# Optimization experiments

Measured on AMD Instinct MI355X. Metric: run time of the kernel, lower is better.

Reference implementation:

```python
"""Hybrid diffusion-backbone trunk: DEPTH=2 layers over latent tokens with a context prefix.

Inputs:
  x      (BATCH, SEQ, D_MODEL)     noisy latent tokens, flattened grid (row = t // GRID_W, col = t % GRID_W)
  c      (BATCH, D_MODEL)          per-sample conditioning vector (timestep + pooled condition)
  ctx    (BATCH, CTX_LEN, D_MODEL) context tokens (un-noised prefix, same trunk weights)
  c_ctx  (D_MODEL,)                learned constant conditioning vector for context tokens
Output:
  (BATCH, SEQ, D_MODEL) latent stream after the two layers.

Layer i (all sub-layers adaLN-modulated, pre-RMSNorm):
  x += 1/2 * gate * SwiGLU_a(mod(x))
  x += gate * Mixer_i(mod(x))   even i: neighbourhood attention heads | sliding-window GQA heads (one projection in, one out)
                                odd  i: dense bidirectional GQA with 2-D axial rotary, swept in 128-query blocks
  x += 1/2 * gate * SwiGLU_b(mod(x))
Context tokens run through the same weights (modulated by c_ctx) and read only context tokens.
"""
import jax, jax.numpy as jnp
from jax import lax

D_MODEL = 2048
BATCH = 1
SEQ = 8192
DEPTH = 2

GRID_W = 64
CTX_LEN = 256
HEAD_DIM = 128
N_HEADS = D_MODEL // HEAD_DIM
NA_HEADS = N_HEADS // 2
NA_WIN_H = 8
NA_WIN_W = 16
SW_HEADS = N_HEADS - NA_HEADS
SW_KV_HEADS = 2
SW_RADIUS = 128
GQA_HEADS = N_HEADS
GQA_KV_HEADS = 4
BLOCK = 128
D_FF = ((8 * D_MODEL // 3 + 255) // 256) * 256
MACARON_WEIGHT = 0.5
ROPE_THETA = 10000.0
EPS = 1e-6
NEG_INF = -1e30
N_MOD = 9
N_EVEN = (DEPTH + 1) // 2
N_ODD = DEPTH // 2
AB_IN = (NA_HEADS + SW_HEADS + 2 * NA_HEADS + 2 * SW_KV_HEADS) * HEAD_DIM
C_IN = (GQA_HEADS + 2 * GQA_KV_HEADS) * HEAD_DIM
ATTN_SCALE = HEAD_DIM ** -0.5


def rms_norm(x, g):
    xf = x.astype(jnp.float32)
    y = xf * lax.rsqrt(jnp.mean(xf * xf, axis=-1, keepdims=True) + EPS)
    return (y * g.astype(jnp.float32)).astype(x.dtype)


def modulate(x, g, shift, scale):
    return rms_norm(x, g) * (1 + scale) + shift


def heads(t, n):
    return t.reshape(t.shape[:-1] + (n, HEAD_DIM))


def swiglu(h, w_gate, w_up, w_down):
    return (jax.nn.silu(h @ w_gate) * (h @ w_up)) @ w_down


def axial_rope_tables(n_tokens):
    t = jnp.arange(n_tokens)
    row = (t // GRID_W).astype(jnp.float32)
    col = (t % GRID_W).astype(jnp.float32)
    axis_dim = HEAD_DIM // 2
    inv = ROPE_THETA ** (-jnp.arange(0, axis_dim, 2, dtype=jnp.float32) / axis_dim)
    ang = jnp.concatenate([row[:, None] * inv, col[:, None] * inv], axis=-1)
    return jnp.cos(ang), jnp.sin(ang)


def apply_rope(x, cos, sin):
    x1, x2 = jnp.split(x.astype(jnp.float32), 2, axis=-1)
    c = cos[None, :, None, :]
    s = sin[None, :, None, :]
    return jnp.concatenate([x1 * c - x2 * s, x1 * s + x2 * c], axis=-1).astype(x.dtype)


def ctx_self_attention(q, k, v, sink=None):
    B, L, Hq, d = q.shape
    Hk = k.shape[2]
    G = Hq // Hk
    qg = q.reshape(B, L, Hk, G, d)
    s = jnp.einsum('blkgd,bmkd->bkglm', qg, k).astype(jnp.float32) * ATTN_SCALE
    if sink is not None:
        sk = jnp.broadcast_to(sink.reshape(Hk, G)[None, :, :, None, None].astype(jnp.float32), s.shape[:-1] + (1,))
        s = jnp.concatenate([s, sk], axis=-1)
    p = jax.nn.softmax(s, axis=-1)[..., :L].astype(v.dtype)
    o = jnp.einsum('bkglm,bmkd->blkgd', p, v)
    return o.reshape(B, L, Hq * d)


def neighbourhood_attention(q, k, v, kc, vc, rel_bias):
    B, S, H, d = q.shape
    rows = S // GRID_W
    wh = min(NA_WIN_H, rows)
    ww = NA_WIN_W
    n_win = wh * ww
    col = jnp.arange(GRID_W)
    cs = jnp.clip(col - ww // 2, 0, GRID_W - ww)
    col_idx = cs[:, None] + jnp.arange(ww)[None, :]
    dc = col_idx - col[:, None]

    def row_block(r):
        rs = jnp.clip(r - wh // 2, 0, rows - wh)
        row_idx = rs + jnp.arange(wh)
        dr = row_idx - r
        tok = (row_idx[None, :, None] * GRID_W + col_idx[:, None, :]).reshape(GRID_W, n_win)
        kw = jnp.take(k, tok, axis=1)
        vw = jnp.take(v, tok, axis=1)
        qr = lax.dynamic_slice_in_dim(q, r * GRID_W, GRID_W, axis=1)
        bias = rel_bias[:, dr[None, :, None] + NA_WIN_H - 1, dc[:, None, :] + NA_WIN_W - 1]
        bias = bias.reshape(H, GRID_W, n_win).astype(jnp.float32)
        s_win = jnp.einsum('bqhd,bqnhd->bhqn', qr, kw).astype(jnp.float32) * ATTN_SCALE + bias[None]
        s_ctx = jnp.einsum('bqhd,bmhd->bhqm', qr, kc).astype(jnp.float32) * ATTN_SCALE
        p = jax.nn.softmax(jnp.concatenate([s_win, s_ctx], axis=-1), axis=-1).astype(v.dtype)
        return (jnp.einsum('bhqn,bqnhd->bqhd', p[..., :n_win], vw)
                + jnp.einsum('bhqm,bmhd->bqhd', p[..., n_win:], vc))

    out = lax.map(row_block, jnp.arange(rows))
    return out.transpose(1, 0, 2, 3, 4).reshape(B, S, H * d)


def sliding_window_attention(q, k, v, kc, vc, sink):
    B, S, Hq, d = q.shape
    Hk = k.shape[2]
    G = Hq // Hk
    L = kc.shape[1]
    nb = S // BLOCK
    pad = ((0, 0), (BLOCK, BLOCK), (0, 0), (0, 0))

    def bands(t):
        tp = jnp.pad(t, pad).reshape(B, nb + 2, BLOCK, Hk, d)
        return jnp.concatenate([tp[:, :-2], tp[:, 1:-1], tp[:, 2:]], axis=2)

    kb = bands(k)
    vb = bands(v)
    qb = q.reshape(B, nb, BLOCK, Hk, G, d)
    s_win = jnp.einsum('bnikgd,bnjkd->bnkgij', qb, kb).astype(jnp.float32) * ATTN_SCALE
    i = jnp.arange(BLOCK)[:, None]
    j = jnp.arange(3 * BLOCK)[None, :]
    rel = j - BLOCK - i
    kpos = jnp.arange(nb)[:, None] * BLOCK - BLOCK + jnp.arange(3 * BLOCK)[None, :]
    valid = (jnp.abs(rel) <= SW_RADIUS)[None] & ((kpos >= 0) & (kpos < S))[:, None, :]
    s_win = jnp.where(valid[None, :, None, None], s_win, NEG_INF)
    s_ctx = jnp.einsum('bnikgd,bmkd->bnkgim', qb, kc).astype(jnp.float32) * ATTN_SCALE
    s_sink = jnp.broadcast_to(sink.reshape(Hk, G)[None, None, :, :, None, None].astype(jnp.float32),
                              s_win.shape[:-1] + (1,))
    p = jax.nn.softmax(jnp.concatenate([s_win, s_ctx, s_sink], axis=-1), axis=-1).astype(v.dtype)
    nw = 3 * BLOCK
    o = (jnp.einsum('bnkgij,bnjkd->bnikgd', p[..., :nw], vb)
         + jnp.einsum('bnkgim,bmkd->bnikgd', p[..., nw:nw + L], vc))
    return o.reshape(B, S, Hq * d)


def dense_block_attention(q, k, v, kc, vc):
    B, S, Hq, d = q.shape
    Hk = k.shape[2]
    G = Hq // Hk
    nb = S // BLOCK
    kk = jnp.concatenate([k, kc], axis=1)
    vv = jnp.concatenate([v, vc], axis=1)
    qb = q.reshape(B, nb, BLOCK, Hk, G, d).transpose(1, 0, 2, 3, 4, 5)

    def blk(qi):
        s = jnp.einsum('bikgd,bjkd->bkgij', qi, kk).astype(jnp.float32) * ATTN_SCALE
        p = jax.nn.softmax(s, axis=-1).astype(vv.dtype)
        return jnp.einsum('bkgij,bjkd->bikgd', p, vv)

    o = lax.map(blk, qb)
    return o.transpose(1, 0, 2, 3, 4, 5).reshape(B, S, Hq * d)


def mixer_na_sw(h, hc, w_in, w_out, na_qg, na_kg, rel_bias, sw_qg, sw_kg, sink, cos, sin, with_ctx):
    qa_d = NA_HEADS * HEAD_DIM
    q_d = qa_d + SW_HEADS * HEAD_DIM
    kva = NA_HEADS * HEAD_DIM
    kvb = SW_KV_HEADS * HEAD_DIM

    def q_split(p):
        qa = rms_norm(heads(p[..., :qa_d], NA_HEADS), na_qg)
        qb = rms_norm(heads(p[..., qa_d:], SW_HEADS), sw_qg)
        return qa, qb

    def kv_split(p):
        ka = rms_norm(heads(p[..., :kva], NA_HEADS), na_kg)
        va = heads(p[..., kva:2 * kva], NA_HEADS)
        kb = rms_norm(heads(p[..., 2 * kva:2 * kva + kvb], SW_KV_HEADS), sw_kg)
        vb = heads(p[..., 2 * kva + kvb:], SW_KV_HEADS)
        return ka, va, kb, vb

    p = h @ w_in
    qa, qb = q_split(p[..., :q_d])
    ka, va, kb, vb = kv_split(p[..., q_d:])
    qb = apply_rope(qb, cos, sin)
    kb = apply_rope(kb, cos, sin)
    ka_c, va_c, kb_c, vb_c = kv_split(hc @ w_in[:, q_d:])
    o_a = neighbourhood_attention(qa, ka, va, ka_c, va_c, rel_bias)
    o_b = sliding_window_attention(qb, kb, vb, kb_c, vb_c, sink)
    out = jnp.concatenate([o_a, o_b], axis=-1) @ w_out
    out_c = None
    if with_ctx:
        qa_c, qb_c = q_split(hc @ w_in[:, :q_d])
        out_c = jnp.concatenate([ctx_self_attention(qa_c, ka_c, va_c),
                                 ctx_self_attention(qb_c, kb_c, vb_c, sink)], axis=-1) @ w_out
    return out, out_c


def mixer_gqa(h, hc, w_in, w_out, q_gain, k_gain, cos, sin, with_ctx):
    qd = GQA_HEADS * HEAD_DIM
    kd = GQA_KV_HEADS * HEAD_DIM
    p = h @ w_in
    q = apply_rope(rms_norm(heads(p[..., :qd], GQA_HEADS), q_gain), cos, sin)
    k = apply_rope(rms_norm(heads(p[..., qd:qd + kd], GQA_KV_HEADS), k_gain), cos, sin)
    v = heads(p[..., qd + kd:], GQA_KV_HEADS)
    pc = hc @ w_in[:, qd:]
    kc = rms_norm(heads(pc[..., :kd], GQA_KV_HEADS), k_gain)
    vc = heads(pc[..., kd:], GQA_KV_HEADS)
    out = dense_block_attention(q, k, v, kc, vc) @ w_out
    out_c = None
    if with_ctx:
        qc = rms_norm(heads(hc @ w_in[:, :qd], GQA_HEADS), q_gain)
        out_c = ctx_self_attention(qc, kc, vc) @ w_out
    return out, out_c


def setup_inputs(seed: int = 0) -> dict:
    key = jax.random.key(seed)
    ks = jax.random.split(key, 24)
    f32 = jnp.float32
    nrm = lambda k, shape, s: jax.random.normal(k, shape, f32) * s
    gain = lambda k, shape: 1.0 + 0.02 * jax.random.normal(k, shape, f32)
    return {
        'x': nrm(ks[0], (BATCH, SEQ, D_MODEL), 1.0),
        'c': nrm(ks[1], (BATCH, D_MODEL), 1.0),
        'ctx': nrm(ks[2], (BATCH, CTX_LEN, D_MODEL), 1.0),
        'c_ctx': nrm(ks[3], (D_MODEL,), 1.0),
        'adaln_w': nrm(ks[4], (DEPTH, D_MODEL, N_MOD * D_MODEL), 0.5 * D_MODEL ** -0.5),
        'adaln_b': nrm(ks[5], (DEPTH, N_MOD * D_MODEL), 0.02),
        'norm_g': gain(ks[6], (DEPTH, 3, D_MODEL)),
        'ffn_w_gate': nrm(ks[7], (DEPTH, 2, D_MODEL, D_FF), D_MODEL ** -0.5),
        'ffn_w_up': nrm(ks[8], (DEPTH, 2, D_MODEL, D_FF), D_MODEL ** -0.5),
        'ffn_w_down': nrm(ks[9], (DEPTH, 2, D_FF, D_MODEL), D_FF ** -0.5),
        'ab_w_in': nrm(ks[10], (N_EVEN, D_MODEL, AB_IN), D_MODEL ** -0.5),
        'ab_w_out': nrm(ks[11], (N_EVEN, N_HEADS * HEAD_DIM, D_MODEL), (N_HEADS * HEAD_DIM) ** -0.5),
        'na_q_gain': gain(ks[12], (N_EVEN, HEAD_DIM)),
        'na_k_gain': gain(ks[13], (N_EVEN, HEAD_DIM)),
        'na_rel_bias': nrm(ks[14], (N_EVEN, NA_HEADS, 2 * NA_WIN_H - 1, 2 * NA_WIN_W - 1), 0.1),
        'sw_q_gain': gain(ks[15], (N_EVEN, HEAD_DIM)),
        'sw_k_gain': gain(ks[16], (N_EVEN, HEAD_DIM)),
        'sw_sink': nrm(ks[17], (N_EVEN, SW_HEADS), 0.5),
        'gqa_w_in': nrm(ks[18], (N_ODD, D_MODEL, C_IN), D_MODEL ** -0.5),
        'gqa_w_out': nrm(ks[19], (N_ODD, GQA_HEADS * HEAD_DIM, D_MODEL), (GQA_HEADS * HEAD_DIM) ** -0.5),
        'gqa_q_gain': gain(ks[20], (N_ODD, HEAD_DIM)),
        'gqa_k_gain': gain(ks[21], (N_ODD, HEAD_DIM)),
    }


def reference(x, c, ctx, c_ctx, adaln_w, adaln_b, norm_g, ffn_w_gate, ffn_w_up, ffn_w_down,
              ab_w_in, ab_w_out, na_q_gain, na_k_gain, na_rel_bias, sw_q_gain, sw_k_gain, sw_sink,
              gqa_w_in, gqa_w_out, gqa_q_gain, gqa_k_gain):
    S = x.shape[1]
    cos, sin = axial_rope_tables(S)
    xc = ctx
    for i in range(DEPTH):
        with_ctx = i < DEPTH - 1
        m = [t[:, None, :] for t in jnp.split(jax.nn.silu(c) @ adaln_w[i] + adaln_b[i], N_MOD, axis=-1)]
        mc = jnp.split(jax.nn.silu(c_ctx) @ adaln_w[i] + adaln_b[i], N_MOD, axis=-1)
        wa = (ffn_w_gate[i, 0], ffn_w_up[i, 0], ffn_w_down[i, 0])
        x = x + MACARON_WEIGHT * m[2] * swiglu(modulate(x, norm_g[i, 0], m[0], m[1]), *wa)
        xc = xc + MACARON_WEIGHT * mc[2] * swiglu(modulate(xc, norm_g[i, 0], mc[0], mc[1]), *wa)
        h = modulate(x, norm_g[i, 1], m[3], m[4])
        hc = modulate(xc, norm_g[i, 1], mc[3], mc[4])
        if i % 2 == 0:
            e = i // 2
            out, out_c = mixer_na_sw(h, hc, ab_w_in[e], ab_w_out[e], na_q_gain[e], na_k_gain[e],
                                     na_rel_bias[e], sw_q_gain[e], sw_k_gain[e], sw_sink[e],
                                     cos, sin, with_ctx)
        else:
            o = i // 2
            out, out_c = mixer_gqa(h, hc, gqa_w_in[o], gqa_w_out[o], gqa_q_gain[o], gqa_k_gain[o],
                                   cos, sin, with_ctx)
        x = x + m[5] * out
        wb = (ffn_w_gate[i, 1], ffn_w_up[i, 1], ffn_w_down[i, 1])
        x = x + MACARON_WEIGHT * m[8] * swiglu(modulate(x, norm_g[i, 2], m[6], m[7]), *wb)
        if with_ctx:
            xc = xc + mc[5] * out_c
            xc = xc + MACARON_WEIGHT * mc[8] * swiglu(modulate(xc, norm_g[i, 2], mc[6], mc[7]), *wb)
    return x
```

## Files before the change

### kernel.hip

```cpp
#include <hip/hip_runtime.h>
#include <hip/hip_cooperative_groups.h>
#include <cstdio>
#include <cstdint>
namespace cg = cooperative_groups;

#ifndef REPMASK
#define REPMASK 0
#endif
#ifndef MK_MULTI
#define MK_MULTI 0
#endif

constexpr int SEQ = 8192, CTXL = 256, MT = SEQ + CTXL, DM = 2048, FF = 5632, NMODV = 9 * DM;
constexpr int AB_IN = 4608, C_IN = 3072, GRIDW = 64;
constexpr float EPS = 1e-6f;
constexpr int NPHASE = 23;
constexpr int NSPLIT_DOWN = 22, NT_SPLIT_DOWN = 4;
constexpr int NSPLIT_OUT = 16, NT_SPLIT_OUT = 2;

constexpr size_t MiB = 1u << 20;
constexpr size_t WS_MOD = 0;
constexpr size_t WS_BAR = 512 * 1024, BAR_BYTES = 16384;
constexpr size_t WS_XC = 1 * MiB;
constexpr size_t WS_PART = 4 * MiB;
constexpr size_t WS_H = 52 * MiB;
constexpr size_t WS_O = 88 * MiB;
constexpr size_t WS_P = 124 * MiB;
constexpr size_t WS_A = 200 * MiB;
constexpr size_t WS_WGU = 292 * MiB;
constexpr size_t WS_WD = 468 * MiB;
constexpr size_t WS_WABIN = 556 * MiB;
constexpr size_t WS_WABOUT = 574 * MiB;
constexpr size_t WS_WGIN = 582 * MiB;
constexpr size_t WS_WGOUT = 594 * MiB;
constexpr size_t WS_END = 602 * MiB;
constexpr size_t WGU_ELEMS = (size_t)2 * FF * DM, WD_ELEMS = (size_t)DM * FF;

constexpr int LDS_BYTES = 143360;
constexpr int MISC_OFF = 135168;

typedef unsigned short bf16_t;
typedef short bf16x8 __attribute__((ext_vector_type(8)));
typedef short s16x4 __attribute__((ext_vector_type(4)));
typedef float f32x4 __attribute__((ext_vector_type(4)));
typedef float f32x2 __attribute__((ext_vector_type(2)));
typedef float f32x16 __attribute__((ext_vector_type(16)));
typedef unsigned u32x4 __attribute__((ext_vector_type(4)));
typedef unsigned u32x2 __attribute__((ext_vector_type(2)));
#define LAS __attribute__((address_space(3)))

__device__ __forceinline__ unsigned cvt_pk_bf16(float lo, float hi) { unsigned r; asm volatile("v_cvt_pk_bf16_f32 %0, %1, %2" : "=v"(r) : "v"(lo), "v"(hi)); return r; }
__device__ __forceinline__ int TID() { int t = threadIdx.x; asm volatile("" : "+v"(t)); return t; }
__device__ __forceinline__ int BID() { int b = blockIdx.x; asm volatile("" : "+s"(b)); return b; }
__device__ __forceinline__ float bf2f(unsigned short b) { return __uint_as_float(((unsigned)b) << 16); }
__device__ __forceinline__ float wave_sum(float v) {
#pragma unroll
    for (int o = 1; o < 64; o <<= 1) v += __shfl_xor(v, o);
    return v;
}

namespace pg8 {
constexpr int BM = 256, BK = 64, HALF = 128, HTB = HALF * BK * 2, STAGE_BYTES = 8 * HTB, NXCD = 8, WGM = 8;
__host__ __device__ __forceinline__ int lds_byte(int r, int c) { const int st = (r >> 4) * 2 + (c >> 5), rr = r & 15, cc = c & 31, ob = rr * 64 + cc * 2; return st * 1024 + (ob ^ (((ob >> 9) & 1) << 5)); }
__host__ __device__ __forceinline__ void stage_rc(int b, int& R, int& C) { const int st = b / 1024, sb = b % 1024, swz = sb ^ (((sb >> 9) & 1) << 5); R = (st >> 1) * 16 + swz / 64; C = (st & 1) * 32 + (swz % 64) / 2; }
__host__ __device__ __forceinline__ int perm32(int rho) { const int n = rho >> 4, i = rho & 15; return 8 * (i >> 2) + 4 * n + (i & 3); }

struct Unit { int pm, pn, k0, nt, split; };
struct Gemm { const bf16_t* A; const bf16_t* Bt; int K; };

struct Sched {
    int nM, nN, nwg, G, c, nt_full, nsplit_units, split_nt, split_pm;
    __device__ __forceinline__ void init(int nM_, int nN_, int K, int G_, int c_, int nsplit, int snt, int spm) {
        nM = nM_; nN = nN_; nwg = nM * nN; G = G_; c = c_; nt_full = K / BK; nsplit_units = nsplit * nN_; split_nt = snt; split_pm = spm; }
    __device__ __forceinline__ bool next(int i, Unit& u) const {
        const long L = (long)i * G + c;
        const bool reg = L < nwg; const int s = reg ? 0 : (int)(L - nwg);
        if (!reg && s >= nsplit_units) return false;
        int wgid = reg ? (int)L : 0; { const int q = nwg / NXCD, r = nwg % NXCD, xcd = wgid % NXCD, off = wgid / NXCD; wgid = (xcd < r ? xcd * (q + 1) : r * (q + 1) + (xcd - r) * q) + off; }
        const int nig = WGM * nN, gid = wgid / nig, fm = gid * WGM, gsz = (nM - fm) < WGM ? (nM - fm) : WGM;
        const int pm_r = fm + ((wgid % nig) % gsz), pn_r = (wgid % nig) / gsz;
        const int pn_s = s % nN, sp_s = s / nN;
        u.pm = __builtin_amdgcn_readfirstlane(reg ? pm_r : split_pm); u.pn = __builtin_amdgcn_readfirstlane(reg ? pn_r : pn_s);
        u.split = __builtin_amdgcn_readfirstlane(reg ? -1 : sp_s); u.k0 = __builtin_amdgcn_readfirstlane(reg ? 0 : sp_s * split_nt); u.nt = __builtin_amdgcn_readfirstlane(reg ? nt_full : split_nt);
        return true;
    }
};

struct EpiBf16 {
    static constexpr bool PERM = true;
    bf16_t* O; int ldc;
    __device__ __forceinline__ void operator()(const f32x4 (&acc)[2][2][4][2], const Unit& u, int wr, int wc, int fr, int fq) const {
        asm volatile("" : "+v"(fr), "+v"(fq));
        const int row0 = u.pm * BM + wr * 64 + fr; const int col0 = u.pn * BM + wc * 32 + 8 * fq;
#pragma unroll
        for (int ai = 0; ai < 2; ++ai)
#pragma unroll
            for (int m = 0; m < 4; ++m) { bf16_t* rowp = O + (size_t)(row0 + ai * HALF + m * 16) * ldc + col0;
#pragma unroll
                for (int bj = 0; bj < 2; ++bj) { const f32x4 v0 = acc[ai][bj][m][0], v1 = acc[ai][bj][m][1];
                    u32x4 w; w.x = cvt_pk_bf16(v0[0], v0[1]); w.y = cvt_pk_bf16(v0[2], v0[3]); w.z = cvt_pk_bf16(v1[0], v1[1]); w.w = cvt_pk_bf16(v1[2], v1[3]);
                    *(u32x4*)(rowp + bj * HALF) = w; } }
    }
};
__device__ __forceinline__ float silu_mul(float g, float u) { const float e = __builtin_amdgcn_exp2f(-g * 1.4426950408889634f); return g * __builtin_amdgcn_rcpf(1.0f + e) * u; }
struct EpiSwiGLU {
    static constexpr bool PERM = true;
    bf16_t* O; int ldc;
    __device__ __forceinline__ void operator()(const f32x4 (&acc)[2][2][4][2], const Unit& u, int wr, int wc, int fr, int fq) const {
        asm volatile("" : "+v"(fr), "+v"(fq));
        const int row0 = u.pm * BM + wr * 64 + fr; const int col0 = u.pn * HALF + wc * 32 + 8 * fq;
#pragma unroll
        for (int ai = 0; ai < 2; ++ai)
#pragma unroll
            for (int m = 0; m < 4; ++m) { bf16_t* rowp = O + (size_t)(row0 + ai * HALF + m * 16) * ldc + col0;
                const f32x4 g0 = acc[ai][0][m][0], g1 = acc[ai][0][m][1], u0 = acc[ai][1][m][0], u1 = acc[ai][1][m][1];
                u32x4 w; w.x = cvt_pk_bf16(silu_mul(g0[0], u0[0]), silu_mul(g0[1], u0[1])); w.y = cvt_pk_bf16(silu_mul(g0[2], u0[2]), silu_mul(g0[3], u0[3]));
                w.z = cvt_pk_bf16(silu_mul(g1[0], u1[0]), silu_mul(g1[1], u1[1])); w.w = cvt_pk_bf16(silu_mul(g1[2], u1[2]), silu_mul(g1[3], u1[3]));
                *(u32x4*)rowp = w; }
    }
};
struct EpiResid {
    static constexpr bool PERM = false;
    const float* Xs; float* X; const float* gate; float coef; float* part;
    __device__ __forceinline__ void operator()(const f32x4 (&acc)[2][2][4][2], const Unit& u, int wr, int wc, int fr, int fq) const {
        asm volatile("" : "+v"(fr), "+v"(fq));
        const int col0 = u.pn * BM + wc * 32 + 4 * fq;
        if (u.split < 0) {
            f32x4 gv[2][2];
#pragma unroll
            for (int bj = 0; bj < 2; ++bj)
#pragma unroll
                for (int n = 0; n < 2; ++n) gv[bj][n] = *(const f32x4*)(gate + col0 + bj * HALF + n * 16) * coef;
#pragma unroll
            for (int ai = 0; ai < 2; ++ai)
#pragma unroll
                for (int m = 0; m < 4; ++m) { const size_t roff = (size_t)(u.pm * BM + ai * HALF + wr * 64 + m * 16 + fr) * DM + col0; float* rowp = X + roff; const float* rows = Xs + roff;
#pragma unroll
                    for (int bj = 0; bj < 2; ++bj)
#pragma unroll
                        for (int n = 0; n < 2; ++n) { *(f32x4*)(rowp + bj * HALF + n * 16) = *(const f32x4*)(rows + bj * HALF + n * 16) + gv[bj][n] * acc[ai][bj][m][n]; }
                    asm volatile("" ::: "memory"); }
        } else {
            float* base = part + (size_t)u.split * 256 * DM;
#pragma unroll
            for (int ai = 0; ai < 2; ++ai)
#pragma unroll
                for (int m = 0; m < 4; ++m) { float* rowp = base + (size_t)(ai * HALF + wr * 64 + m * 16 + fr) * DM + col0;
#pragma unroll
                    for (int bj = 0; bj < 2; ++bj)
#pragma unroll
                        for (int n = 0; n < 2; ++n) *(f32x4*)(rowp + bj * HALF + n * 16) = acc[ai][bj][m][n]; }
        }
    }
};

template <class Epi, bool ALIGN_EPI, bool SP2>
__device__ __forceinline__ void gemm_phase(LAS unsigned char* lds, const Gemm g, const Sched& S, const Epi& E) {
    const int tid = TID(), wid = __builtin_amdgcn_readfirstlane(tid >> 6), lane = tid & 63, wr = wid >> 2, wc = wid & 3, fr = lane & 15, fq = lane >> 4;
    const int K = g.K;
    unsigned voffA[2], voffB[2];
#pragma unroll
    for (int i = 0; i < 2; ++i) { int R, C; stage_rc(tid * 16 + i * 8192, R, C); const int Rb = Epi::PERM ? ((R & ~31) + perm32(R & 31)) : R;
        voffA[i] = (unsigned)(R * K + C) * 2u; voffB[i] = (unsigned)(Rb * K + C) * 2u; }
    const size_t kstep = (size_t)(BK * 2);
    const size_t hstep = (size_t)HALF * K * 2;
    const size_t tstep = 2 * hstep;
    const unsigned ldsw = (unsigned)wid * 1024u;
    const int aoff = lds_byte(wr * 64 + fr, fq * 8), boff = lds_byte(wc * 32 + fr, fq * 8);
#define PG8_SA(b, h) (((b) * 2 + (h)) * HTB)
#define PG8_SB(b, h) ((4 + (b) * 2 + (h)) * HTB)
#define PG8_STAGE(bufoff, gbase, voff) do { _Pragma("unroll") for (int _i = 0; _i < 2; ++_i) \
        __builtin_amdgcn_global_load_lds((const unsigned*)((const char*)(gbase) + (voff)[_i]), (LAS unsigned*)(lds + (bufoff) + ldsw + _i * 8192), 16, 0, 0); } while (0)
#define PG8_LDA(dst, b, h) do { _Pragma("unroll") for (int m = 0; m < 4; ++m) _Pragma("unroll") for (int k = 0; k < 2; ++k) dst[m][k] = *(const LAS bf16x8*)(lds + PG8_SA(b, h) + aoff + m * 2048 + k * 1024); } while (0)
#define PG8_LDB(dst, b, h) do { _Pragma("unroll") for (int n = 0; n < 2; ++n) _Pragma("unroll") for (int k = 0; k < 2; ++k) dst[n][k] = *(const LAS bf16x8*)(lds + PG8_SB(b, h) + boff + n * 2048 + k * 1024); } while (0)
#define PG8_MMA(ai, bj, At, Bt) do { __builtin_amdgcn_s_setprio(1); _Pragma("unroll") for (int m = 0; m < 4; ++m) _Pragma("unroll") for (int n = 0; n < 2; ++n) _Pragma("unroll") for (int k = 0; k < 2; ++k) \
        acc[ai][bj][m][n] = __builtin_amdgcn_mfma_f32_16x16x32_bf16(Bt[n][k], At[m][k], acc[ai][bj][m][n], 0, 0, 0); __builtin_amdgcn_s_setprio(0); } while (0)
#define PG8_WAIT_V(n) asm volatile("s_waitcnt vmcnt(" #n ")" ::: "memory")
#define PG8_WAIT_L(n) asm volatile("s_waitcnt lgkmcnt(" #n ")" ::: "memory")
#define PG8_BAR __builtin_amdgcn_s_barrier()
#define PG8_SCHED __builtin_amdgcn_sched_barrier(0)
    Unit cur, nxt; int ui = 0;
    if (!S.next(0, cur)) return;
    f32x4 acc[2][2][4][2];
#pragma unroll
    for (int a = 0; a < 2; ++a)
#pragma unroll
        for (int b = 0; b < 2; ++b)
#pragma unroll
            for (int m = 0; m < 4; ++m)
#pragma unroll
                for (int n = 0; n < 2; ++n) acc[a][b][m][n] = (f32x4){0.f, 0.f, 0.f, 0.f};
    bf16x8 At[4][2], B0[2][2], B1[2][2];
    const char* cA = (const char*)g.A + (size_t)cur.pm * tstep + (size_t)cur.k0 * kstep; const char* cB = (const char*)g.Bt + (size_t)cur.pn * tstep + (size_t)cur.k0 * kstep;
    if constexpr (SP2) {
        PG8_STAGE(PG8_SB(0, 0), cB, voffB); PG8_STAGE(PG8_SB(0, 1), cB + hstep, voffB); PG8_STAGE(PG8_SA(0, 0), cA, voffA); PG8_STAGE(PG8_SA(0, 1), cA + hstep, voffA);
        if (wr == 1) PG8_BAR;
        PG8_WAIT_V(2); PG8_BAR;
        PG8_STAGE(PG8_SB(1, 0), cB + kstep, voffB); PG8_STAGE(PG8_SA(1, 0), cA + kstep, voffA); PG8_STAGE(PG8_SB(1, 1), cB + hstep + kstep, voffB);
        PG8_WAIT_V(6); PG8_BAR;
    } else {
        PG8_STAGE(PG8_SB(0, 0), cB, voffB); PG8_STAGE(PG8_SA(0, 0), cA, voffA); PG8_STAGE(PG8_SB(0, 1), cB + hstep, voffB); PG8_STAGE(PG8_SA(0, 1), cA + hstep, voffA);
        if (wr == 1) PG8_BAR;
        PG8_WAIT_V(4); PG8_BAR;
        PG8_STAGE(PG8_SB(1, 0), cB + kstep, voffB); PG8_STAGE(PG8_SA(1, 0), cA + kstep, voffA); PG8_STAGE(PG8_SB(1, 1), cB + hstep + kstep, voffB);
        PG8_WAIT_V(6); PG8_BAR;
    }
    for (;;) {
        const bool has_next = S.next(ui + 1, nxt);
        const int nt = cur.nt;
        const char* nA = has_next ? (const char*)g.A + (size_t)nxt.pm * tstep + (size_t)nxt.k0 * kstep : cA; const char* nB = has_next ? (const char*)g.Bt + (size_t)nxt.pn * tstep + (size_t)nxt.k0 * kstep : cB;
        for (int t = 0; t < nt; t += 2) {
            const bool last = (t == nt - 2);
            const char* a1 = cA + (size_t)(t + 1) * kstep;
            const char* a2 = last ? nA : cA + (size_t)(t + 2) * kstep; const char* b2 = last ? nB : cB + (size_t)(t + 2) * kstep;
            const char* a3 = a2 + kstep; const char* b3 = b2 + kstep;
            if constexpr (SP2) {
            PG8_LDB(B0, 0, 0); PG8_LDB(B1, 0, 1); PG8_SCHED; PG8_LDA(At, 0, 0); PG8_STAGE(PG8_SA(1, 1), a1 + hstep, voffA);
            PG8_WAIT_V(8); PG8_WAIT_L(0); PG8_BAR; PG8_MMA(0, 0, At, B0); PG8_MMA(0, 1, At, B1); PG8_BAR; PG8_SCHED;
            PG8_LDA(At, 0, 1); PG8_STAGE(PG8_SB(0, 0), b2, voffB); PG8_STAGE(PG8_SB(0, 1), b2 + hstep, voffB); PG8_STAGE(PG8_SA(0, 0), a2, voffA);
            PG8_WAIT_V(8); PG8_WAIT_L(0); PG8_BAR; PG8_MMA(1, 0, At, B0); PG8_MMA(1, 1, At, B1); PG8_BAR; PG8_SCHED;
            PG8_LDB(B0, 1, 0); PG8_LDB(B1, 1, 1); PG8_SCHED; PG8_LDA(At, 1, 0); PG8_STAGE(PG8_SA(0, 1), a2 + hstep, voffA);
            PG8_WAIT_V(8); PG8_WAIT_L(0); PG8_BAR; PG8_MMA(0, 0, At, B0); PG8_MMA(0, 1, At, B1); PG8_BAR; PG8_SCHED;
            PG8_LDA(At, 1, 1); PG8_STAGE(PG8_SB(1, 0), b3, voffB); PG8_STAGE(PG8_SB(1, 1), b3 + hstep, voffB); PG8_STAGE(PG8_SA(1, 0), a3, voffA);
            PG8_WAIT_V(8); PG8_WAIT_L(0); PG8_BAR; PG8_MMA(1, 0, At, B0); PG8_MMA(1, 1, At, B1); PG8_BAR; PG8_SCHED;
            } else {
            PG8_LDB(B0, 0, 0); PG8_SCHED; PG8_LDA(At, 0, 0); PG8_STAGE(PG8_SA(1, 1), a1 + hstep, voffA);
            PG8_WAIT_L(8); PG8_BAR; PG8_WAIT_L(0); PG8_MMA(0, 0, At, B0); PG8_BAR; PG8_SCHED;
            PG8_LDB(B1, 0, 1); PG8_STAGE(PG8_SB(0, 0), b2, voffB);
            PG8_BAR; PG8_WAIT_L(0); PG8_MMA(0, 1, At, B1); PG8_BAR;
            PG8_LDA(At, 0, 1); PG8_STAGE(PG8_SA(0, 0), a2, voffA);
            PG8_BAR; PG8_WAIT_L(0); PG8_MMA(1, 0, At, B0); PG8_BAR; PG8_SCHED;
            PG8_STAGE(PG8_SB(0, 1), b2 + hstep, voffB);
            PG8_WAIT_V(6); PG8_BAR; PG8_MMA(1, 1, At, B1); PG8_BAR;
            PG8_LDB(B0, 1, 0); PG8_SCHED; PG8_LDA(At, 1, 0); PG8_STAGE(PG8_SA(0, 1), a2 + hstep, voffA);
            PG8_WAIT_L(8); PG8_BAR; PG8_WAIT_L(0); PG8_MMA(0, 0, At, B0); PG8_BAR; PG8_SCHED;
            PG8_LDB(B1, 1, 1); PG8_STAGE(PG8_SB(1, 0), b3, voffB);
            PG8_BAR; PG8_WAIT_L(0); PG8_MMA(0, 1, At, B1); PG8_BAR;
            PG8_LDA(At, 1, 1); PG8_STAGE(PG8_SA(1, 0), a3, voffA);
            PG8_BAR; PG8_WAIT_L(0); PG8_MMA(1, 0, At, B0); PG8_BAR; PG8_SCHED;
            PG8_STAGE(PG8_SB(1, 1), b3 + hstep, voffB);
            PG8_WAIT_V(6); PG8_BAR; PG8_MMA(1, 1, At, B1); PG8_BAR;
            }
        }
        if constexpr (ALIGN_EPI) { if (wr == 0) PG8_BAR; }
        E(acc, cur, wr, wc, fr, fq);
        if (!has_next) break;
#pragma unroll
        for (int a = 0; a < 2; ++a)
#pragma unroll
            for (int b = 0; b < 2; ++b)
#pragma unroll
                for (int m = 0; m < 4; ++m)
#pragma unroll
                    for (int n = 0; n < 2; ++n) acc[a][b][m][n] = (f32x4){0.f, 0.f, 0.f, 0.f};
        cur = nxt; cA = nA; cB = nB; ++ui;
        if constexpr (ALIGN_EPI) { if (wr == 1) PG8_BAR; }
    }
    PG8_WAIT_V(0);
    if constexpr (!ALIGN_EPI) { if (wr == 0) PG8_BAR; }
    PG8_BAR;
#undef PG8_SA
#undef PG8_SB
#undef PG8_STAGE
#undef PG8_LDA
#undef PG8_LDB
#undef PG8_MMA
#undef PG8_WAIT_V
#undef PG8_WAIT_L
#undef PG8_BAR
#undef PG8_SCHED
}
}

namespace att {
constexpr int D = 128, NW = 8, QBLK = 32, KVBLK = 64;
constexpr float SCALE = 0.088388347648318440f;
constexpr float INV_SCALE = 11.313708498984761f;
constexpr float THR = 8.f;
constexpr float NEG = -1e30f;
constexpr size_t SHM_V = KVBLK * D * 2, SHM_K = KVBLK * D * 2, SHM_ATTN = 2 * SHM_V + 2 * SHM_K + NW * 64 * 4;
constexpr int BIAS_OFF = (int)SHM_ATTN;
enum { DENSE = 0, NA = 1, SW = 2 };
#define KSWZ(row, colB) ((row) * 256 + ((colB) ^ (((row) & 7) << 4)))
#define SBAR() __builtin_amdgcn_sched_barrier(0)
__device__ __forceinline__ int crow(int r, int hi) { return (r & 3) + 8 * (r >> 2) + 4 * hi; }

__device__ __forceinline__ void partialSM(f32x16& p0, f32x16& p1, float& m_reg, float& mn, float& alpha) {
  constexpr float C = SCALE * 1.4426950408889634f;
  float pmax = p0[0];
#pragma unroll
  for (int r = 1; r < 16; ++r) pmax = fmaxf(pmax, p0[r]);
#pragma unroll
  for (int r = 0; r < 16; ++r) pmax = fmaxf(pmax, p1[r]);
  { auto rr = __builtin_amdgcn_permlane32_swap(__float_as_uint(pmax), __float_as_uint(pmax), false, false);
    pmax = fmaxf(__uint_as_float(rr[0]), __uint_as_float(rr[1])); }
  if (__builtin_expect(__all(pmax - m_reg <= THR / SCALE), 1)) { mn = m_reg; alpha = 1.f; }
  else { mn = fmaxf(m_reg, pmax); alpha = __builtin_amdgcn_exp2f((m_reg - mn) * C); m_reg = mn; }
  float mnC = -mn * C;
#pragma unroll
  for (int r = 0; r < 16; ++r) p0[r] = fmaf(p0[r], C, mnC);
#pragma unroll
  for (int r = 0; r < 16; ++r) p1[r] = fmaf(p1[r], C, mnC);
#pragma unroll
  for (int r = 0; r < 16; ++r) p0[r] = __builtin_amdgcn_exp2f(p0[r]);
}
__device__ __forceinline__ void finishSM(f32x16& p0, f32x16& p1, float alpha, float& l_reg, bf16x8& pa0, bf16x8& pa1, bf16x8& pa2, bf16x8& pa3) {
#pragma unroll
  for (int r = 0; r < 16; ++r) p1[r] = __builtin_amdgcn_exp2f(p1[r]);
  float ps = 0;
#pragma unroll
  for (int r = 0; r < 16; ++r) ps += p0[r];
#pragma unroll
  for (int r = 0; r < 16; ++r) ps += p1[r];
  { auto rr = __builtin_amdgcn_permlane32_swap(__float_as_uint(ps), __float_as_uint(ps), false, false);
    ps = __uint_as_float(rr[0]) + __uint_as_float(rr[1]); }
  l_reg = l_reg * alpha + ps;
#define PK4(P, BASE, OUT) do { unsigned a0 = cvt_pk_bf16(P[BASE + 0], P[BASE + 1]), a1 = cvt_pk_bf16(P[BASE + 2], P[BASE + 3]);   \
    unsigned b0 = cvt_pk_bf16(P[BASE + 4], P[BASE + 5]), b1 = cvt_pk_bf16(P[BASE + 6], P[BASE + 7]);                              \
    auto r0 = __builtin_amdgcn_permlane32_swap(a0, b0, false, false); auto r1 = __builtin_amdgcn_permlane32_swap(a1, b1, false, false); \
    u32x4 w = {r0[0], r1[0], r0[1], r1[1]}; OUT = *reinterpret_cast<bf16x8*>(&w); } while (0)
  PK4(p0, 0, pa0); PK4(p0, 8, pa1); PK4(p1, 0, pa2); PK4(p1, 8, pa3);
#undef PK4
}
__device__ __forceinline__ void qkt(f32x16& p0, f32x16& p1, const bf16_t* Ks, const bf16x8* qr, int r32, int hi) {
  p0 = f32x16{}; p1 = f32x16{};
#pragma unroll
  for (int d0 = 0; d0 < 8; ++d0) { int cb = (d0 * 16 + hi * 8) * 2;
    bf16x8 b0 = *reinterpret_cast<const bf16x8*>((const char*)Ks + KSWZ(r32, cb));
    bf16x8 b1 = *reinterpret_cast<const bf16x8*>((const char*)Ks + KSWZ(32 + r32, cb));
    p0 = __builtin_amdgcn_mfma_f32_32x32x16_bf16(b0, qr[d0], p0, 0, 0, 0);
    p1 = __builtin_amdgcn_mfma_f32_32x32x16_bf16(b1, qr[d0], p1, 0, 0, 0); }
}
__device__ __forceinline__ int v_st(int k, int c) { const int kk = (k & ~0xC) | ((k & 4) << 1) | ((k & 8) >> 1); return ((kk >> 3) * 4 + (c >> 5)) * 512 + ((kk & 7) * 32 + (c & 31)) * 2; }
__device__ __forceinline__ int v_rd_base(int lane) { return ((lane & 3) << 3) | (((lane >> 2) & 3) << 6) | (((lane >> 4) & 1) << 5) | (((lane >> 5) & 1) << 8); }
constexpr int v_rd_off(int d0, int ks, int half) { return d0 * 512 + ks * 4096 + half * 2048; }
template <int OFF> __device__ __forceinline__ s16x4 tr_read(int vb) {
  s16x4 r; asm volatile("ds_read_b64_tr_b16 %0, %1 offset:%2" : "=&v"(r) : "v"(vb), "i"(OFF) : "memory"); return r;
}
template <int D0> __device__ __forceinline__ void pv_one(f32x16& od, int vb, bf16x8 pa0, bf16x8 pa1, bf16x8 pa2, bf16x8 pa3) {
  const s16x4 l0 = tr_read<v_rd_off(D0, 0, 0)>(vb), h0 = tr_read<v_rd_off(D0, 0, 1)>(vb), l1 = tr_read<v_rd_off(D0, 1, 0)>(vb), h1 = tr_read<v_rd_off(D0, 1, 1)>(vb);
  const s16x4 l2 = tr_read<v_rd_off(D0, 2, 0)>(vb), h2 = tr_read<v_rd_off(D0, 2, 1)>(vb), l3 = tr_read<v_rd_off(D0, 3, 0)>(vb), h3 = tr_read<v_rd_off(D0, 3, 1)>(vb);
  asm volatile("s_waitcnt lgkmcnt(0)" ::: "memory"); SBAR();
#define PK(L, H) (bf16x8){L[0], L[1], L[2], L[3], H[0], H[1], H[2], H[3]}
  od = __builtin_amdgcn_mfma_f32_32x32x16_bf16(pa0, PK(l0, h0), od, 0, 0, 0);
  od = __builtin_amdgcn_mfma_f32_32x32x16_bf16(pa1, PK(l1, h1), od, 0, 0, 0);
  od = __builtin_amdgcn_mfma_f32_32x32x16_bf16(pa2, PK(l2, h2), od, 0, 0, 0);
  od = __builtin_amdgcn_mfma_f32_32x32x16_bf16(pa3, PK(l3, h3), od, 0, 0, 0);
#undef PK
}
__device__ __forceinline__ void pv_d0(f32x16* o, int vb, bf16x8 pa0, bf16x8 pa1, bf16x8 pa2, bf16x8 pa3) {
  pv_one<0>(o[0], vb, pa0, pa1, pa2, pa3); pv_one<1>(o[1], vb, pa0, pa1, pa2, pa3); pv_one<2>(o[2], vb, pa0, pa1, pa2, pa3); pv_one<3>(o[3], vb, pa0, pa1, pa2, pa3);
}

struct UnitP { const bf16_t* Q; const bf16_t* K; const bf16_t* V; bf16_t* O; int ldq, ldk, ldo, NT, base_row, qb; float sink_l2e; };

template <int MODE> __device__ __forceinline__ int tile_row0(const UnitP& u, int t) {
  if (MODE == DENSE) return u.base_row + KVBLK * t;
  if (t < 4) return SEQ + KVBLK * t;
  if (MODE == NA) { int R0 = 4 * u.qb - 4; R0 = R0 < 0 ? 0 : (R0 > 120 ? 120 : R0); int kr = R0 + t - 4; kr = kr > 127 ? 127 : kr; return kr * 64; }
  int k0 = 256 * u.qb - 128 + 64 * (t - 4); k0 = k0 < 0 ? 0 : (k0 > SEQ - 64 ? SEQ - 64 : k0); return k0;
}
template <int MODE> __device__ __forceinline__ void mask_tile(f32x16& p0, f32x16& p1, const UnitP& u, int t, int wid, int r32, int hi, const float* biasL) {
  if (MODE == DENSE) return;
  if (t < 4) return;
  if (MODE == SW) {
    const int kpos0 = 256 * u.qb - 128 + 64 * (t - 4); int qpos = 256 * u.qb + wid * 32 + r32; int hi_ = hi;
    asm volatile("" : "+v"(qpos), "+v"(hi_));
#pragma unroll
    for (int r = 0; r < 16; ++r) { const int k0 = kpos0 + crow(r, hi_), k1 = k0 + 32; const int d0 = k0 - qpos, d1 = k1 - qpos;
      const bool v0 = (k0 >= 0) && (k0 < SEQ) && (d0 <= 128) && (d0 >= -128); const bool v1 = (k1 >= 0) && (k1 < SEQ) && (d1 <= 128) && (d1 >= -128);
      p0[r] = v0 ? p0[r] : NEG; p1[r] = v1 ? p1[r] : NEG; }
  } else {
    int R0 = 4 * u.qb - 4; R0 = R0 < 0 ? 0 : (R0 > 120 ? 120 : R0); const int kr = R0 + t - 4;
    const int rq = 4 * u.qb + (wid >> 1); int rs = rq - 4; rs = rs < 0 ? 0 : (rs > 120 ? 120 : rs);
    const bool rowvalid = (kr >= rs) && (kr < rs + 8);
    if (!rowvalid) {
#pragma unroll
      for (int r = 0; r < 16; ++r) { p0[r] = NEG; p1[r] = NEG; }
      return; }
    int cq = (wid & 1) * 32 + r32; int hi_ = hi;
    asm volatile("" : "+v"(cq), "+v"(hi_));
    int cs = cq - 8; cs = cs < 0 ? 0 : (cs > 48 ? 48 : cs);
    int brow = kr - rq + 7; brow = brow < 0 ? 0 : (brow > 14 ? 14 : brow);
    const float* bl = biasL + brow * 31 + 15 - cq;
#pragma unroll
    for (int r = 0; r < 16; ++r) { const int k0 = crow(r, hi_), k1 = k0 + 32;
      const bool v0 = rowvalid && (k0 >= cs) && (k0 < cs + 16); const bool v1 = rowvalid && (k1 >= cs) && (k1 < cs + 16);
      int i0 = k0 - cq; i0 = i0 < -15 ? -15 : (i0 > 15 ? 15 : i0); int i1 = k1 - cq; i1 = i1 < -15 ? -15 : (i1 > 15 ? 15 : i1);
      const float b0 = bl[cq + i0], b1 = bl[cq + i1];
      p0[r] = v0 ? p0[r] + b0 : NEG; p1[r] = v1 ? p1[r] + b1 : NEG;
      SBAR(); }
  }
}

template <int MODE, int SDEPTH>
__device__ __forceinline__ void attn_unit(const UnitP& u, char* lds) {
  const int tid = TID(), wid = tid >> 6, lane = tid & 63, r32 = lane & 31, hi = lane >> 5;
  bf16_t* V_lds = (bf16_t*)lds; bf16_t* K_lds = (bf16_t*)(lds + 2 * SHM_V);
  float* ws = (float*)(lds + 2 * SHM_V + 2 * SHM_K) + wid * 64; float* li_l = ws; float* al_l = ws + 32;
  const float* biasL = (const float*)(lds + BIAS_OFF);
  const bf16_t* __restrict__ Kh = u.K; const bf16_t* __restrict__ Vh = u.V; const int LDK = u.ldk;
  float m_reg = -1e30f, l_reg = 0; f32x16 o[4] = {}; bf16x8 qr[8];
  const bf16_t* Qw = u.Q + (long)(wid * QBLK + r32) * u.ldq + hi * 8;
#pragma unroll
  for (int d0 = 0; d0 < 8; ++d0) qr[d0] = *reinterpret_cast<const bf16x8*>(Qw + d0 * 16);
  const int vb0 = (int)(uintptr_t)V_lds + v_rd_base(lane);
  struct { bf16x8 vs0, vs1, ks0, ks1; } sr_[SDEPTH];
#define SLOAD(i, k0) do { int t_ = tid; if (MODE != DENSE) asm volatile("" : "+v"(t_)); const int sr = t_ >> 4, sc = (t_ & 15) * 8; \
    const long _r0 = (long)((k0) + sr) * LDK + sc, _r1 = (long)((k0) + 32 + sr) * LDK + sc; \
    sr_[i].vs0 = *reinterpret_cast<const bf16x8*>(&Vh[_r0]); sr_[i].vs1 = *reinterpret_cast<const bf16x8*>(&Vh[_r1]); \
    sr_[i].ks0 = *reinterpret_cast<const bf16x8*>(&Kh[_r0]); sr_[i].ks1 = *reinterpret_cast<const bf16x8*>(&Kh[_r1]); } while (0)
#define SWRITE(b, i) do { int t_ = tid; if (MODE != DENSE) asm volatile("" : "+v"(t_)); const int sr = t_ >> 4, sc = (t_ & 15) * 8, vst0 = v_st(sr, sc), vst1 = v_st(32 + sr, sc); \
    *(bf16x8*)((char*)V_lds + (b) * SHM_V + vst0) = sr_[i].vs0;          \
    *(bf16x8*)((char*)V_lds + (b) * SHM_V + vst1) = sr_[i].vs1; int kc = sc * 2;               \
    *(bf16x8*)((char*)K_lds + (b) * SHM_K + KSWZ(sr, kc)) = sr_[i].ks0;                       \
    *(bf16x8*)((char*)K_lds + (b) * SHM_K + KSWZ(32 + sr, kc)) = sr_[i].ks1; } while (0)
#define SWAIT() do { if constexpr (SDEPTH == 2) asm volatile("s_waitcnt vmcnt(4)" ::: "memory"); else asm volatile("s_waitcnt vmcnt(0)" ::: "memory"); } while (0)
#define RESC(a) do { if (__any((a) < 1.f)) { if (hi == 0) al_l[r32] = (a); asm volatile("s_waitcnt lgkmcnt(0)" ::: "memory"); \
    _Pragma("unroll") for (int d = 0; d < 4; ++d) _Pragma("unroll") for (int r = 0; r < 16; ++r) o[d][r] *= al_l[crow(r, hi)]; } } while (0)
#define ROW0(t) tile_row0<MODE>(u, (t))
  f32x16 pA0, pA1, pB0, pB1; float mnA, mnB, alA, alB; bf16x8 pa0, pa1, pa2, pa3; const int NT = u.NT;
  constexpr int SE = 0, SO = SDEPTH - 1;
  SLOAD(SE, ROW0(0)); asm volatile("s_waitcnt vmcnt(0)" ::: "memory"); SWRITE(0, SE); __syncthreads();
  qkt(pA0, pA1, K_lds, qr, r32, hi); mask_tile<MODE>(pA0, pA1, u, 0, wid, r32, hi, biasL); partialSM(pA0, pA1, m_reg, mnA, alA);
  SLOAD(SO, ROW0(1)); if constexpr (SDEPTH == 2) { if (2 < NT) SLOAD(SE, ROW0(2)); }
  SWAIT(); SWRITE(1, SO); __syncthreads();
  for (int j = 1; j + 1 < NT; j += 2) {
    SBAR(); qkt(pB0, pB1, (bf16_t*)((char*)K_lds + SHM_K), qr, r32, hi);
    finishSM(pA0, pA1, alA, l_reg, pa0, pa1, pa2, pa3); SBAR();
    SLOAD(SO, ROW0(j + SDEPTH)); SBAR();
    pv_d0(o, vb0, pa0, pa1, pa2, pa3); mask_tile<MODE>(pB0, pB1, u, j, wid, r32, hi, biasL); partialSM(pB0, pB1, m_reg, mnB, alB);
    __syncthreads(); SWAIT(); SWRITE(0, SE);
    RESC(alB); __syncthreads();
    SBAR(); qkt(pA0, pA1, K_lds, qr, r32, hi);
    finishSM(pB0, pB1, alB, l_reg, pa0, pa1, pa2, pa3); SBAR();
    if (SDEPTH == 1 || j + 3 < NT) SLOAD(SE, ROW0(j + 1 + SDEPTH)); SBAR();
    pv_d0(o, vb0 + (int)SHM_V, pa0, pa1, pa2, pa3); mask_tile<MODE>(pA0, pA1, u, j + 1, wid, r32, hi, biasL); partialSM(pA0, pA1, m_reg, mnA, alA);
    __syncthreads(); SWAIT(); SWRITE(1, SO);
    RESC(alA); __syncthreads();
  }
  SBAR(); qkt(pB0, pB1, (bf16_t*)((char*)K_lds + SHM_K), qr, r32, hi);
  finishSM(pA0, pA1, alA, l_reg, pa0, pa1, pa2, pa3); SBAR();
  pv_d0(o, vb0, pa0, pa1, pa2, pa3); mask_tile<MODE>(pB0, pB1, u, NT - 1, wid, r32, hi, biasL); partialSM(pB0, pB1, m_reg, mnB, alB);
  __syncthreads(); RESC(alB);
  finishSM(pB0, pB1, alB, l_reg, pa0, pa1, pa2, pa3); SBAR();
  pv_d0(o, vb0 + (int)SHM_V, pa0, pa1, pa2, pa3);
  l_reg += __builtin_amdgcn_exp2f(u.sink_l2e - m_reg * (SCALE * 1.4426950408889634f));
  if (hi == 0) li_l[r32] = l_reg; asm volatile("s_waitcnt lgkmcnt(0)" ::: "memory");
  float rli[16];
#pragma unroll
  for (int r = 0; r < 16; ++r) rli[r] = __builtin_amdgcn_rcpf(li_l[crow(r, hi)]);
  bf16_t* Ow = u.O + (long)(wid * QBLK) * u.ldo;
#pragma unroll
  for (int r = 0; r < 16; ++r) { int orow = crow(r, hi);
#pragma unroll
    for (int d0 = 0; d0 < 4; ++d0) { const float v = o[d0][r] * rli[r]; Ow[(long)orow * u.ldo + d0 * 32 + r32] = (bf16_t)(cvt_pk_bf16(v, v) & 0xffffu); } }
  __syncthreads();
#undef SLOAD
#undef SWRITE
#undef SWAIT
#undef RESC
#undef ROW0
}
#undef KSWZ
#undef SBAR
}

struct Args { const float* in[22]; float* out; unsigned char* ws; int ph_lo, ph_hi; };
enum { I_X = 0, I_C, I_CTX, I_CCTX, I_ADAW, I_ADAB, I_NORMG, I_WG, I_WU, I_WD, I_ABIN, I_ABOUT, I_NAQG, I_NAKG, I_NABIAS, I_SWQG, I_SWKG, I_SINK, I_GIN, I_GOUT, I_GQG, I_GKG };

__device__ __forceinline__ unsigned f2bf(float f) { unsigned u = __builtin_bit_cast(unsigned, f); return (u + 0x7fffu + ((u >> 16) & 1u)) >> 16; }
__device__ __forceinline__ unsigned pk2(float lo, float hi) { return f2bf(lo) | (f2bf(hi) << 16); }
__device__ __forceinline__ void transpose_item(const float* __restrict__ W, int K, int N, bf16_t* WT, int mode, LAS float* scr, int item, int lane) {
    const int nblk = N / 32, kb = item / nblk, nb = item % nblk, k0 = 64 * kb, n0 = 32 * nb;
#pragma unroll 8
    for (int i = 0; i < 32; ++i) { const int kk = 2 * i + (lane >> 5); scr[kk * 33 + (lane & 31)] = W[(size_t)(k0 + kk) * N + n0 + (lane & 31)]; }
    asm volatile("s_waitcnt lgkmcnt(0)" ::: "memory");
    const int c = lane & 7;
    const int rbase = (mode == 0) ? n0 : ((n0 >> 7) * 256 + (n0 & 127) + (mode == 2 ? 128 : 0));
#pragma unroll
    for (int j = 0; j < 4; ++j) { const int n = (lane >> 3) + 8 * j; const LAS float* s = scr + (8 * c) * 33 + n;
        u32x4 o; o.x = pk2(s[0 * 33], s[1 * 33]); o.y = pk2(s[2 * 33], s[3 * 33]); o.z = pk2(s[4 * 33], s[5 * 33]); o.w = pk2(s[6 * 33], s[7 * 33]);
        *(u32x4*)(WT + (size_t)(rbase + n) * K + k0 + 8 * c) = o; }
    asm volatile("s_waitcnt lgkmcnt(0)" ::: "memory");
}
__device__ __forceinline__ void phase0(const Args& a, unsigned char* lds_g, int G) {
    const int tid = TID(), lane = tid & 63, wave = tid >> 6; const int bid = BID();
    float* sc = (float*)lds_g;
    float* red = sc + 4096;
    for (int i = tid; i < DM; i += 512) { const float c = a.in[I_C][i]; sc[i] = c / (1.0f + __expf(-c)); const float cc = a.in[I_CCTX][i]; sc[DM + i] = cc / (1.0f + __expf(-cc)); }
    __syncthreads();
    float* mod = (float*)(a.ws + WS_MOD);
    for (int unit = bid; unit < 256; unit += G) {
        const int layer = unit >> 7, col0 = (unit & 127) * 144;
        f32x4 a1 = {0.f, 0.f, 0.f, 0.f}, a2 = {0.f, 0.f, 0.f, 0.f};
        if (lane < 36) {
            const float* W = a.in[I_ADAW] + (size_t)layer * DM * NMODV + col0 + 4 * lane;
            for (int k = wave * 256; k < wave * 256 + 256; k += 8) {
                f32x4 w[8];
#pragma unroll
                for (int q = 0; q < 8; ++q) w[q] = __builtin_nontemporal_load((const f32x4*)(W + (size_t)(k + q) * NMODV));
#pragma unroll
                for (int q = 0; q < 8; ++q) { a1 += w[q] * sc[k + q]; a2 += w[q] * sc[DM + k + q]; }
            }
#pragma unroll
            for (int e = 0; e < 4; ++e) { red[(wave * 2 + 0) * 144 + 4 * lane + e] = a1[e]; red[(wave * 2 + 1) * 144 + 4 * lane + e] = a2[e]; }
        }
        __syncthreads();
        if (tid < 288) { const int v = tid / 144, j = tid % 144; float s = a.in[I_ADAB][layer * NMODV + col0 + j];
#pragma unroll
            for (int w = 0; w < 8; ++w) s += red[(w * 2 + v) * 144 + j];
            mod[(size_t)(layer * 2 + v) * NMODV + col0 + j] = s; }
        __syncthreads();
    }
    LAS float* scr = (LAS float*)((LAS unsigned char*)lds_g + wave * 16384);
    const int gw = bid * 8 + wave, NGW = G * 8;
    constexpr int I_GU1 = (DM / 64) * (FF / 32);
    constexpr int I_D1 = (FF / 64) * (DM / 32);
    constexpr int I_GU = 8 * I_GU1, I_D = 4 * I_D1, I_ABI = (DM / 64) * (AB_IN / 32), I_SQ = (DM / 64) * (DM / 32), I_GI = (DM / 64) * (C_IN / 32);
    constexpr int NITEMS = I_GU + I_D + I_ABI + I_SQ + I_GI + I_SQ;
    bf16_t* wgu = (bf16_t*)(a.ws + WS_WGU); bf16_t* wd = (bf16_t*)(a.ws + WS_WD);
    for (int it = gw; it < NITEMS; it += NGW) {
        int r = it;
        if (r < I_GU) { const int q = r / I_GU1, lf = q >> 1, gu = q & 1; r -= q * I_GU1;
            transpose_item((gu ? a.in[I_WU] : a.in[I_WG]) + (size_t)lf * DM * FF, DM, FF, wgu + (size_t)lf * WGU_ELEMS, 1 + gu, scr, r, lane); continue; }
        r -= I_GU;
        if (r < I_D) { const int lf = r / I_D1; r -= lf * I_D1; transpose_item(a.in[I_WD] + (size_t)lf * FF * DM, FF, DM, wd + (size_t)lf * WD_ELEMS, 0, scr, r, lane); continue; }
        r -= I_D;
        if (r < I_ABI) { transpose_item(a.in[I_ABIN], DM, AB_IN, (bf16_t*)(a.ws + WS_WABIN), 0, scr, r, lane); continue; }
        r -= I_ABI;
        if (r < I_SQ) { transpose_item(a.in[I_ABOUT], DM, DM, (bf16_t*)(a.ws + WS_WABOUT), 0, scr, r, lane); continue; }
        r -= I_SQ;
        if (r < I_GI) { transpose_item(a.in[I_GIN], DM, C_IN, (bf16_t*)(a.ws + WS_WGIN), 0, scr, r, lane); continue; }
        r -= I_GI;
        transpose_item(a.in[I_GOUT], DM, DM, (bf16_t*)(a.ws + WS_WGOUT), 0, scr, r, lane);
    }
}

__device__ __forceinline__ void modulate_phase(const float* xsrc, float* xcopy, const float* csrc, float* cdst, const float* part, int nsplit, const float* cgate, float ccoef,
                                               const float* g, const float* shift_l, const float* scale_l, const float* shift_c, const float* scale_c, bf16_t* h, int nrows, int G) {
    const int tid = TID(), lane = tid & 63, wave = tid >> 6;
    const int gw = BID() * 8 + wave, NGW = G * 8;
    for (int row = gw; row < nrows; row += NGW) {
        const bool isctx = row >= SEQ;
        f32x4 v[8];
        if (!isctx) {
            const f32x4* xr = (const f32x4*)(xsrc + (size_t)row * DM) + lane;
#pragma unroll
            for (int j = 0; j < 8; ++j) v[j] = xr[64 * j];
            if (xcopy) { f32x4* xo = (f32x4*)(xcopy + (size_t)row * DM) + lane;
#pragma unroll
                for (int j = 0; j < 8; ++j) xo[64 * j] = v[j]; }
        } else {
            const int r = row - SEQ;
            const f32x4* xr = (const f32x4*)(csrc + (size_t)r * DM) + lane;
#pragma unroll
            for (int j = 0; j < 8; ++j) v[j] = xr[64 * j];
            if (nsplit > 0) {
                f32x4 s[8];
#pragma unroll
                for (int j = 0; j < 8; ++j) s[j] = (f32x4){0.f, 0.f, 0.f, 0.f};
                for (int sp = 0; sp < nsplit; ++sp) { const f32x4* pr = (const f32x4*)(part + ((size_t)sp * 256 + r) * DM) + lane;
#pragma unroll
                    for (int j = 0; j < 8; ++j) s[j] += pr[64 * j]; }
#pragma unroll
                for (int j = 0; j < 8; ++j) { const f32x4 gt = *((const f32x4*)cgate + lane + 64 * j); v[j] += ccoef * gt * s[j]; }
            }
            if (cdst) { f32x4* xo = (f32x4*)(cdst + (size_t)r * DM) + lane;
#pragma unroll
                for (int j = 0; j < 8; ++j) xo[64 * j] = v[j]; }
        }
        float ss = 0.f;
#pragma unroll
        for (int j = 0; j < 8; ++j) ss += (v[j].x * v[j].x + v[j].y * v[j].y) + (v[j].z * v[j].z + v[j].w * v[j].w);
        const float rstd = 1.0f / sqrtf(wave_sum(ss) * (1.0f / DM) + EPS);
        const f32x4* sh = (const f32x4*)(isctx ? shift_c : shift_l) + lane; const f32x4* scl = (const f32x4*)(isctx ? scale_c : scale_l) + lane;
        const f32x4* gg = (const f32x4*)g + lane;
        u32x2* ho = (u32x2*)(h + (size_t)row * DM) + lane;
#pragma unroll
        for (int j = 0; j < 8; ++j) { const f32x4 y = (v[j] * rstd) * gg[64 * j]; const f32x4 z = y * (scl[64 * j] + 1.0f) + sh[64 * j];
            u32x2 w; w.x = cvt_pk_bf16(z.x, z.y); w.y = cvt_pk_bf16(z.z, z.w); ho[64 * j] = w; }
    }
}

__device__ __forceinline__ void qknorm_phase(const Args& a, int layer, int G, bf16_t* Pout) {
    const int tid = TID(), lane = tid & 63, wave = tid >> 6, hw = lane >> 5, l5 = lane & 31;
    const int gw = BID() * 8 + wave, NGW = G * 8;
    bf16_t* P = (bf16_t*)(a.ws + WS_P); const int ld = layer == 0 ? AB_IN : C_IN;
    const int npairs = layer == 0 ? 13 : 10;
    const int d0 = 2 * l5, d1 = d0 + 1;
    const float inv0 = exp2f(-(float)(d0 & 31) * (13.287712379549449f / 32.0f)), inv1 = exp2f(-(float)(d1 & 31) * (13.287712379549449f / 32.0f));
    for (int row = gw; row < MT; row += NGW) {
        const bool isctx = row >= SEQ;
        const float pos = (l5 < 16) ? (float)(row >> 6) : (float)(row & 63);
        float c0 = 1.f, s0 = 0.f, c1 = 1.f, s1 = 0.f;
        if (!isctx) { float rv0 = pos * inv0 * 0.15915494309189535f, rv1 = pos * inv1 * 0.15915494309189535f; rv0 -= floorf(rv0); rv1 -= floorf(rv1);
            s0 = __builtin_amdgcn_sinf(rv0); c0 = __builtin_amdgcn_cosf(rv0); s1 = __builtin_amdgcn_sinf(rv1); c1 = __builtin_amdgcn_cosf(rv1); }
        bf16_t* prow = P + (size_t)row * ld; bf16_t* orow = Pout + (size_t)row * ld;
        for (int it = 0; it < npairs; ++it) {
            int slot = 2 * it + hw; const float* gain; bool rope;
            if (layer == 0) { if (slot >= 24) slot += 8;
                if (slot < 8) { gain = a.in[I_NAQG]; rope = false; } else if (slot < 16) { gain = a.in[I_SWQG]; rope = true; }
                else if (slot < 24) { gain = a.in[I_NAKG]; rope = false; } else { gain = a.in[I_SWKG]; rope = true; } }
            else { if (slot < 16) gain = a.in[I_GQG]; else gain = a.in[I_GKG]; rope = true; }
            unsigned* p1 = (unsigned*)(prow + slot * 128 + d0); unsigned* p2 = (unsigned*)(prow + slot * 128 + 64 + d0);
            const unsigned w1 = *p1, w2 = *p2;
            float x10 = __uint_as_float(w1 << 16), x11 = __uint_as_float(w1 & 0xffff0000u), x20 = __uint_as_float(w2 << 16), x21 = __uint_as_float(w2 & 0xffff0000u);
            float ss = x10 * x10 + x11 * x11 + x20 * x20 + x21 * x21;
#pragma unroll
            for (int o = 1; o < 32; o <<= 1) ss += __shfl_xor(ss, o);
            const float rstd = 1.0f / sqrtf(ss * (1.0f / 128.0f) + EPS);
            x10 = x10 * rstd * gain[d0]; x11 = x11 * rstd * gain[d1]; x20 = x20 * rstd * gain[64 + d0]; x21 = x21 * rstd * gain[64 + d1];
            float y10 = x10, y11 = x11, y20 = x20, y21 = x21;
            if (rope && !isctx) { y10 = x10 * c0 - x20 * s0; y20 = x10 * s0 + x20 * c0; y11 = x11 * c1 - x21 * s1; y21 = x11 * s1 + x21 * c1; }
            *(unsigned*)(orow + slot * 128 + d0) = cvt_pk_bf16(y10, y11); *(unsigned*)(orow + slot * 128 + 64 + d0) = cvt_pk_bf16(y20, y21);
        }
    }
}

__device__ __forceinline__ void attn_phase0(const Args& a, unsigned char* lds_g, int G) {
    bf16_t* P = (bf16_t*)(a.ws + WS_P); bf16_t* O = (bf16_t*)(a.ws + WS_O);
    float* biasL = (float*)(lds_g + att::BIAS_OFF);
    const int tid0 = TID();
    for (int un = BID(); un < 528; un += G) {
        att::UnitP u; u.ldq = AB_IN; u.ldk = AB_IN; u.ldo = DM; u.sink_l2e = -INFINITY;
        if (un < 256) {
            const int h = un & 7, qb = un >> 3;
            for (int i = tid0; i < 465; i += 512) biasL[i] = a.in[I_NABIAS][h * 465 + i] * att::INV_SCALE;
            __syncthreads();
            u.Q = P + (size_t)(256 * qb) * AB_IN + h * 128; u.K = P + (16 + h) * 128; u.V = P + (24 + h) * 128; u.O = O + (size_t)(256 * qb) * DM + h * 128;
            u.NT = 16; u.base_row = 0; u.qb = qb;
            att::attn_unit<att::NA, 1>(u, (char*)lds_g);
        } else if (un < 512) {
            const int hq = (un - 256) & 7, qb = (un - 256) >> 3, kvh = hq >> 2;
            u.Q = P + (size_t)(256 * qb) * AB_IN + (8 + hq) * 128; u.K = P + (32 + kvh) * 128; u.V = P + (34 + kvh) * 128; u.O = O + (size_t)(256 * qb) * DM + (8 + hq) * 128;
            u.NT = 12; u.base_row = 0; u.qb = qb; u.sink_l2e = a.in[I_SINK][hq] * 1.4426950408889634f;
            att::attn_unit<att::SW, 1>(u, (char*)lds_g);
        } else {
            const int hh = un - 512;
            u.Q = P + (size_t)SEQ * AB_IN + hh * 128; u.O = O + (size_t)SEQ * DM + hh * 128;
            const bool nah = hh < 8; const int hq = nah ? 0 : hh - 8, kvh = hq >> 2;
            const int kslot = nah ? 16 + hh : 32 + kvh, vslot = nah ? 24 + hh : 34 + kvh;
            u.K = P + kslot * 128; u.V = P + vslot * 128;
            const float sk = a.in[I_SINK][hq] * 1.4426950408889634f; u.sink_l2e = nah ? -INFINITY : sk;
            u.NT = 4; u.base_row = SEQ; u.qb = 0;
            att::attn_unit<att::DENSE, 2>(u, (char*)lds_g);
        }
    }
}
__device__ __forceinline__ void attn_phase1(const Args& a, unsigned char* lds_g, int G) {
    bf16_t* P = (bf16_t*)(a.ws + WS_P); bf16_t* O = (bf16_t*)(a.ws + WS_O);
    const int bid = BID();
    for (int i = 0;; ++i) {
        int un;
        if ((G & 7) == 0) { const int x = bid & 7, j = (bid >> 3) + i * (G >> 3); if (j >= 64) break; un = x * 64 + j; }
        else { un = bid + i * G; if (un >= 512) break; }
        const int h = un >> 5, qb = un & 31, kvh = h >> 2;
        att::UnitP u; u.ldq = C_IN; u.ldk = C_IN; u.ldo = DM; u.sink_l2e = -INFINITY;
        u.Q = P + (size_t)(256 * qb) * C_IN + h * 128; u.K = P + (16 + kvh) * 128; u.V = P + (20 + kvh) * 128; u.O = O + (size_t)(256 * qb) * DM + h * 128;
        u.NT = MT / 64; u.base_row = 0; u.qb = qb;
        att::attn_unit<att::DENSE, 2>(u, (char*)lds_g);
    }
}

#define XB_TMO      128
#define XB_XCNT(j)  (256  + 64 * (j))
#define XB_XSUB(j)  (1280 + 64 * (j))
#define XB_XGEN(j)  (2304 + 64 * (j))
#define XB_TOP      3328
#define XB_TOPGEN   3392
#define XCD_BAR_WORDS 3456
#define XB_SPIN_CAP (1u << 18)
__device__ __forceinline__ unsigned xb_ld(unsigned* p)              { return __hip_atomic_load(p, __ATOMIC_RELAXED, __HIP_MEMORY_SCOPE_AGENT); }
__device__ __forceinline__ unsigned xb_add(unsigned* p, unsigned v) { return __hip_atomic_fetch_add(p, v, __ATOMIC_RELAXED, __HIP_MEMORY_SCOPE_AGENT); }
__device__ __forceinline__ unsigned xb_xcc_id() { return (unsigned)__builtin_amdgcn_s_getreg((3 << 11) | 20) & 0xFu; }
#define XB_SPIN(cond, bar) do { unsigned _sp = 0; while (cond) { __builtin_amdgcn_s_sleep(1); \
    if ((++_sp & 255u) == 0u) { if (xb_ld(&(bar)[XB_TMO])) break; if (_sp > XB_SPIN_CAP) { atomicAdd(&(bar)[XB_TMO], 1u); break; } } } } while (0)
struct XcdBarrier { unsigned* bar; unsigned x; volatile LAS unsigned* st; };
__device__ __forceinline__ XcdBarrier xcd_barrier_post(unsigned* bar, volatile LAS unsigned* st) {
    XcdBarrier b; b.bar = bar; b.x = xb_xcc_id(); b.st = st;
    if (threadIdx.x == 0) (void)xb_add(&bar[XB_XCNT(b.x)], 1u);
    return b;
}
__device__ __forceinline__ void xcd_barrier_complete(unsigned* bar, unsigned x, unsigned& nloc, unsigned& nx) {
    const unsigned G = gridDim.x * gridDim.y * gridDim.z;
    unsigned sum, cnt, mine, sp = 0u;
    for (;;) {
        sum = 0u; cnt = 0u; mine = 0u;
#pragma unroll
        for (unsigned j = 0; j < 16; ++j) { const unsigned c = xb_ld(&bar[XB_XCNT(j)]); sum += c; cnt += (c > 0u) ? 1u : 0u; mine = (j == x) ? c : mine; }
        if (sum == G) break;
        __builtin_amdgcn_s_sleep(1);
        if ((++sp & 255u) == 0u) { if (xb_ld(&bar[XB_TMO])) break; if (sp > XB_SPIN_CAP) { atomicAdd(&bar[XB_TMO], 1u); break; } }
    }
    nloc = mine > 0u ? mine : 1u; nx = cnt > 0u ? cnt : 1u;
}
__device__ __forceinline__ void xcd_barrier(const XcdBarrier& b) {
    asm volatile("s_waitcnt vmcnt(0)" ::: "memory");
    __syncthreads();
    if (threadIdx.x == 0) {
        unsigned* bar = b.bar;
        __builtin_amdgcn_s_waitcnt(0);
        unsigned nloc = b.st[0], nx = b.st[1];
        if (nloc == 0u) { xcd_barrier_complete(bar, b.x, nloc, nx); b.st[0] = nloc; b.st[1] = nx; }
        const unsigned old = xb_add(&bar[XB_XSUB(b.x)], 1u);
        const unsigned gen = old / nloc;
        if (old + 1u == (gen + 1u) * nloc) {
            __builtin_amdgcn_fence(__ATOMIC_RELEASE, "agent");
            asm volatile("s_waitcnt vmcnt(0)" ::: "memory");
            const unsigned og = xb_add(&bar[XB_TOP], 1u);
            const unsigned tg = og / nx;
            if (og + 1u == (tg + 1u) * nx) xb_add(&bar[XB_TOPGEN], 1u);
            else XB_SPIN(xb_ld(&bar[XB_TOPGEN]) == tg, bar);
            __builtin_amdgcn_fence(__ATOMIC_ACQUIRE, "agent");
            xb_add(&bar[XB_XGEN(b.x)], 1u);
            asm volatile("s_waitcnt vmcnt(0)" ::: "memory");
        } else {
            XB_SPIN(xb_ld(&bar[XB_XGEN(b.x)]) == gen, bar);
            __builtin_amdgcn_fence(__ATOMIC_ACQUIRE, "agent");
            asm volatile("s_waitcnt vmcnt(0)" ::: "memory");
        }
    }
    __syncthreads();
}

__global__ void __launch_bounds__(512, 2) mk_fwd(Args a) {
    extern __shared__ __attribute__((aligned(16))) unsigned char lds[];
    cg::grid_group grid = cg::this_grid();
    const int G = gridDim.x;
    LAS unsigned char* lds3 = (LAS unsigned char*)lds;
    volatile LAS unsigned* misc = (volatile LAS unsigned*)(lds3 + MISC_OFF);
    if (threadIdx.x < 2) misc[threadIdx.x] = 0u;
    __syncthreads();
    XcdBarrier bar = xcd_barrier_post((unsigned*)(a.ws + WS_BAR), misc);
    float* mod = (float*)(a.ws + WS_MOD);
    float* xc = (float*)(a.ws + WS_XC); float* part = (float*)(a.ws + WS_PART);
    bf16_t* H = (bf16_t*)(a.ws + WS_H); bf16_t* O = (bf16_t*)(a.ws + WS_O); bf16_t* P = (bf16_t*)(a.ws + WS_P); bf16_t* A = (bf16_t*)(a.ws + WS_A);
    for (int ph = a.ph_lo; ph < a.ph_hi; ++ph) {
        if (ph == 0) { phase0(a, lds, G); if (REPMASK & 1) { __syncthreads(); phase0(a, lds, G); } }
        else {
            const int layer = (ph - 1) / 11, sub = (ph - 1) % 11;
            const float* mL = mod + (size_t)(layer * 2 + 0) * NMODV; const float* mC = mod + (size_t)(layer * 2 + 1) * NMODV;
            const bool with_ctx = layer == 0;
            if (sub == 0 || sub == 3 || sub == 8) {
                const int k = sub == 0 ? 0 : (sub == 3 ? 1 : 2);
                const bool first = (ph == 1);
                const float* xsrc = (ph <= 3) ? a.in[I_X] : a.out; float* xcopy = nullptr;
                const float* csrc = first ? a.in[I_CTX] : xc;
                const bool upd_prev = (sub == 0 && layer == 1);
                const int nsplit = (upd_prev || sub == 3) ? NSPLIT_DOWN : ((sub == 8) ? NSPLIT_OUT : 0);
                const float* cgate = upd_prev ? (mod + (size_t)(0 * 2 + 1) * NMODV + 8 * DM) : (sub == 3 ? mC + 2 * DM : mC + 5 * DM);
                const float ccoef = (sub == 8) ? 1.0f : 0.5f;
                const int nrows = (sub == 8 && !with_ctx) ? SEQ : MT;
                modulate_phase(xsrc, xcopy, csrc, xc, part, nsplit, cgate, ccoef, a.in[I_NORMG] + (size_t)(layer * 3 + k) * DM,
                               mL + (3 * k) * DM, mL + (3 * k + 1) * DM, mC + (3 * k) * DM, mC + (3 * k + 1) * DM, H, nrows, G);
                if (REPMASK & 64) modulate_phase(xsrc, nullptr, xc, nullptr, part, 0, cgate, ccoef, a.in[I_NORMG] + (size_t)(layer * 3 + k) * DM,
                               mL + (3 * k) * DM, mL + (3 * k + 1) * DM, mC + (3 * k) * DM, mC + (3 * k + 1) * DM, H, nrows, G);
            } else if (sub == 1 || sub == 9) {
                const int f = sub == 1 ? 0 : 1; const int nM = (f == 1 && !with_ctx) ? SEQ / 256 : MT / 256;
                pg8::Gemm g{H, (const bf16_t*)(a.ws + WS_WGU) + (size_t)(layer * 2 + f) * WGU_ELEMS, DM};
                pg8::Sched S; S.init(nM, 2 * FF / 256, DM, G, BID(), 0, 0, 0);
                pg8::EpiSwiGLU E{A, FF};
                pg8::gemm_phase<pg8::EpiSwiGLU, true, true>(lds3, g, S, E);
                if (REPMASK & 2) pg8::gemm_phase<pg8::EpiSwiGLU, true, true>(lds3, g, S, E);
            } else if (sub == 2 || sub == 10) {
                const int f = sub == 2 ? 0 : 1; const bool ctxrows = !(f == 1 && !with_ctx);
                pg8::Gemm g{A, (const bf16_t*)(a.ws + WS_WD) + (size_t)(layer * 2 + f) * WD_ELEMS, FF};
                pg8::Sched S; S.init(SEQ / 256, DM / 256, FF, G, BID(), ctxrows ? NSPLIT_DOWN : 0, NT_SPLIT_DOWN, SEQ / 256);
                pg8::EpiResid E{(ph == 3) ? a.in[I_X] : (const float*)a.out, a.out, mL + (f == 0 ? 2 : 8) * DM, 0.5f, part};
                pg8::gemm_phase<pg8::EpiResid, true, true>(lds3, g, S, E);
                if (REPMASK & 256) { pg8::EpiResid E2{(const float*)P, (float*)P, mL + (f == 0 ? 2 : 8) * DM, 0.5f, part}; pg8::gemm_phase<pg8::EpiResid, true, true>(lds3, g, S, E2); }
            } else if (sub == 4) {
                const int N = layer == 0 ? AB_IN : C_IN;
                pg8::Gemm g{H, (const bf16_t*)(a.ws + (layer == 0 ? WS_WABIN : WS_WGIN)), DM};
                pg8::Sched S; S.init(MT / 256, N / 256, DM, G, BID(), 0, 0, 0);
                pg8::EpiBf16 E{P, N};
                pg8::gemm_phase<pg8::EpiBf16, true, true>(lds3, g, S, E);
                if (REPMASK & 16) pg8::gemm_phase<pg8::EpiBf16, true, true>(lds3, g, S, E);
            } else if (sub == 5) { qknorm_phase(a, layer, G, P); if (REPMASK & 128) qknorm_phase(a, layer, G, A); }
            else if (sub == 6) { if (layer == 0) { attn_phase0(a, lds, G); if (REPMASK & 32) attn_phase0(a, lds, G); } else { attn_phase1(a, lds, G); if (REPMASK & 4) attn_phase1(a, lds, G); } }
            else if (sub == 7) {
                pg8::Gemm g{O, (const bf16_t*)(a.ws + (layer == 0 ? WS_WABOUT : WS_WGOUT)), DM};
                pg8::Sched S; S.init(SEQ / 256, DM / 256, DM, G, BID(), with_ctx ? NSPLIT_OUT : 0, NT_SPLIT_OUT, SEQ / 256);
                pg8::EpiResid E{a.out, a.out, mL + 5 * DM, 1.0f, part};
                pg8::gemm_phase<pg8::EpiResid, true, true>(lds3, g, S, E);
                if (REPMASK & 512) { pg8::EpiResid E2{(const float*)A, (float*)A, mL + 5 * DM, 1.0f, part}; pg8::gemm_phase<pg8::EpiResid, true, true>(lds3, g, S, E2); }
            }
        }
        if (ph + 1 < a.ph_hi) {
            if (a.ph_lo < 0) grid.sync(); else xcd_barrier(bar);
            if (REPMASK & 8) xcd_barrier(bar); }
    }
}

extern "C" void kernel_launch(void* const* d_in, const int* in_sizes, int n_in, void* d_out, int out_size, void* d_ws, size_t ws_size, hipStream_t stream) {
    static int grid = 0;
    if (grid == 0) {
        if (n_in != 22 || out_size != SEQ * DM || ws_size < WS_END) { fprintf(stderr, "kernel_launch: unexpected shapes (n_in %d out %d ws %zu)\n", n_in, out_size, ws_size); grid = -1; return; }
        int dev = 0, cus = 0, per_cu = 0;
        hipGetDevice(&dev); hipDeviceGetAttribute(&cus, hipDeviceAttributeMultiprocessorCount, dev);
        if (hipFuncSetAttribute((const void*)mk_fwd, hipFuncAttributeMaxDynamicSharedMemorySize, LDS_BYTES) != hipSuccess) { fprintf(stderr, "kernel_launch: hipFuncSetAttribute failed\n"); grid = -1; return; }
        if (hipOccupancyMaxActiveBlocksPerMultiprocessor(&per_cu, (const void*)mk_fwd, 512, LDS_BYTES) != hipSuccess || per_cu < 1) { fprintf(stderr, "kernel_launch: occupancy query gave %d\n", per_cu); per_cu = 1; }
        (void)hipGetLastError();
        grid = cus * per_cu;
        if (grid > 256) grid = 256;
    }
    if (grid < 0) return;
    if (hipMemsetAsync((char*)d_ws + WS_BAR, 0, BAR_BYTES, stream) != hipSuccess) { fprintf(stderr, "kernel_launch: memset failed\n"); return; }
    Args a{};
    for (int i = 0; i < 22; ++i) a.in[i] = (const float*)d_in[i];
    a.out = (float*)d_out; a.ws = (unsigned char*)d_ws;
#if MK_MULTI
    for (int p = 0; p < NPHASE; ++p) { a.ph_lo = p; a.ph_hi = p + 1; hipLaunchKernelGGL(mk_fwd, dim3(grid), dim3(512), LDS_BYTES, stream, a); }
#else
    a.ph_lo = 0; a.ph_hi = NPHASE;
    void* args[] = {&a};
    hipError_t e = hipLaunchCooperativeKernel((const void*)mk_fwd, dim3(grid), dim3(512), args, LDS_BYTES, stream);
    if (e != hipSuccess) fprintf(stderr, "cooperative launch failed: %s (grid %d)\n", hipGetErrorString(e), grid);
#endif
}
```

Baseline: 3.915 ms.

## Fuse QK RMSNorm and axial RoPE into the input-projection GEMM epilogue

Removes the separate qknorm phase and its grid barrier. Per-head RMS norm, gain and 2-D rotary are applied inside the in-projection GEMM epilogue. B rows are permuted so each wave holds the rotary pair columns (d, d+64), and row sums of squares are exchanged through a new LDS region. Kernel arguments are also read straight from the kernarg segment instead of the Args struct. This saves a full read and write of the projection buffer plus one phase sync, at the cost of extra epilogue work and an LDS barrier per tile.

After: 3.806 ms. 1.03x faster.

```diff
diff --git a/kernel.hip b/kernel.hip
--- a/kernel.hip
+++ b/kernel.hip
@@ -14,7 +14,7 @@
 constexpr int SEQ = 8192, CTXL = 256, MT = SEQ + CTXL, DM = 2048, FF = 5632, NMODV = 9 * DM;
 constexpr int AB_IN = 4608, C_IN = 3072, GRIDW = 64;
 constexpr float EPS = 1e-6f;
-constexpr int NPHASE = 23;
+constexpr int NPHASE = 21;
 constexpr int NSPLIT_DOWN = 22, NT_SPLIT_DOWN = 4;
 constexpr int NSPLIT_OUT = 16, NT_SPLIT_OUT = 2;
 
@@ -37,7 +37,8 @@
 constexpr size_t WGU_ELEMS = (size_t)2 * FF * DM, WD_ELEMS = (size_t)DM * FF;
 
 constexpr int LDS_BYTES = 143360;
-constexpr int MISC_OFF = 135168;
+constexpr int XCH_OFF = 131072;
+constexpr int MISC_OFF = 141312;
 
 typedef unsigned short bf16_t;
 typedef short bf16x8 __attribute__((ext_vector_type(8)));
@@ -65,6 +66,7 @@
 __host__ __device__ __forceinline__ void stage_rc(int b, int& R, int& C) { const int st = b / 1024, sb = b % 1024, swz = sb ^ (((sb >> 9) & 1) << 5); R = (st >> 1) * 16 + swz / 64; C = (st & 1) * 32 + (swz % 64) / 2; }
 __host__ __device__ __forceinline__ int perm32(int rho) { const int n = rho >> 4, i = rho & 15; return 8 * (i >> 2) + 4 * n + (i & 3); }
 
+__host__ __device__ __forceinline__ int permrope(int s) { return 64 * ((s >> 4) & 1) + 16 * (s >> 5) + (s & 15); }
 struct Unit { int pm, pn, k0, nt, split; };
 struct Gemm { const bf16_t* A; const bf16_t* Bt; int K; };
 
@@ -86,25 +88,9 @@
     }
 };
 
-struct EpiBf16 {
-    static constexpr bool PERM = true;
-    bf16_t* O; int ldc;
-    __device__ __forceinline__ void operator()(const f32x4 (&acc)[2][2][4][2], const Unit& u, int wr, int wc, int fr, int fq) const {
-        asm volatile("" : "+v"(fr), "+v"(fq));
-        const int row0 = u.pm * BM + wr * 64 + fr; const int col0 = u.pn * BM + wc * 32 + 8 * fq;
-#pragma unroll
-        for (int ai = 0; ai < 2; ++ai)
-#pragma unroll
-            for (int m = 0; m < 4; ++m) { bf16_t* rowp = O + (size_t)(row0 + ai * HALF + m * 16) * ldc + col0;
-#pragma unroll
-                for (int bj = 0; bj < 2; ++bj) { const f32x4 v0 = acc[ai][bj][m][0], v1 = acc[ai][bj][m][1];
-                    u32x4 w; w.x = cvt_pk_bf16(v0[0], v0[1]); w.y = cvt_pk_bf16(v0[2], v0[3]); w.z = cvt_pk_bf16(v1[0], v1[1]); w.w = cvt_pk_bf16(v1[2], v1[3]);
-                    *(u32x4*)(rowp + bj * HALF) = w; } }
-    }
-};
 __device__ __forceinline__ float silu_mul(float g, float u) { const float e = __builtin_amdgcn_exp2f(-g * 1.4426950408889634f); return g * __builtin_amdgcn_rcpf(1.0f + e) * u; }
 struct EpiSwiGLU {
-    static constexpr bool PERM = true;
+    static constexpr int PERM = 1;
     bf16_t* O; int ldc;
     __device__ __forceinline__ void operator()(const f32x4 (&acc)[2][2][4][2], const Unit& u, int wr, int wc, int fr, int fq) const {
         asm volatile("" : "+v"(fr), "+v"(fq));
@@ -120,7 +106,7 @@
     }
 };
 struct EpiResid {
-    static constexpr bool PERM = false;
+    static constexpr int PERM = 0;
     const float* Xs; float* X; const float* gate; float coef; float* part;
     __device__ __forceinline__ void operator()(const f32x4 (&acc)[2][2][4][2], const Unit& u, int wr, int wc, int fr, int fq) const {
         asm volatile("" : "+v"(fr), "+v"(fq));
@@ -154,13 +140,79 @@
     }
 };
 
+struct EpiQK {
+    static constexpr int PERM = 2;
+    bf16_t* O; int ldc; int layer; const float* g0; const float* g1; const float* g2; const float* g3; LAS float* xch;
+    __device__ __forceinline__ void operator()(const f32x4 (&acc)[2][2][4][2], const Unit& u, int wr, int wc, int fr, int fq) const {
+        asm volatile("" : "+v"(fr), "+v"(fq));
+        const int pn = u.pn;
+        const float* const q0 = g0; const float* const q1 = g1; const float* const q2 = g2; const float* const q3 = g3; const int lay = layer;
+        const int kind0 = (pn < 4) ? 1 : ((pn < 8) ? 2 : ((pn < 12) ? 1 : ((pn == 16) ? 2 : 0))), kind1 = (pn < 10) ? 2 : 0;
+        const float* const gain0 = (pn < 4) ? q0 : ((pn < 8) ? q1 : ((pn < 12) ? q2 : q3)); const float* const gain1 = (pn < 8) ? q0 : q1;
+        const int kind = lay == 0 ? kind0 : kind1; const float* const gain = lay == 0 ? gain0 : gain1;
+        const bool latent = u.pm < SEQ / 256;
+        const int dl = 16 * wc + 4 * fq;
+        bf16_t* obase = O + (size_t)(u.pm * BM + wr * 64 + fr) * ldc + pn * BM + dl;
+        if (kind == 0) {
+#pragma unroll
+            for (int ai = 0; ai < 2; ++ai)
+#pragma unroll
+                for (int m = 0; m < 4; ++m)
+#pragma unroll
+                    for (int bj = 0; bj < 2; ++bj) { bf16_t* p = obase + (size_t)(ai * HALF + m * 16) * ldc + bj * HALF; const f32x4 x1 = acc[ai][bj][m][0], x2 = acc[ai][bj][m][1];
+                        u32x2 w1, w2; w1.x = cvt_pk_bf16(x1[0], x1[1]); w1.y = cvt_pk_bf16(x1[2], x1[3]); w2.x = cvt_pk_bf16(x2[0], x2[1]); w2.y = cvt_pk_bf16(x2[2], x2[3]);
+                        *(u32x2*)p = w1; *(u32x2*)(p + 64) = w2; }
+            return;
+        }
+        LAS float* xr = xch + ((wr * 128 + fr) * 8 + wc);
+#pragma unroll
+        for (int ai = 0; ai < 2; ++ai)
+#pragma unroll
+            for (int m = 0; m < 4; ++m)
+#pragma unroll
+                for (int bj = 0; bj < 2; ++bj) { const f32x4 x1 = acc[ai][bj][m][0], x2 = acc[ai][bj][m][1];
+                    float s = (x1[0] * x1[0] + x1[1] * x1[1]) + (x1[2] * x1[2] + x1[3] * x1[3]) + (x2[0] * x2[0] + x2[1] * x2[1]) + (x2[2] * x2[2] + x2[3] * x2[3]);
+                    s += __shfl_xor(s, 16); s += __shfl_xor(s, 32);
+                    if (fq == 0) xr[(ai * 64 + m * 16) * 8 + bj * 4] = s; }
+        asm volatile("s_waitcnt lgkmcnt(0)" ::: "memory"); __builtin_amdgcn_s_barrier(); asm volatile("" ::: "memory");
+        const f32x4 ga = *(const f32x4*)(gain + dl), gb = *(const f32x4*)(gain + 64 + dl);
+        const bool rope = (kind == 2) && latent;
+        float inv[4];
+#pragma unroll
+        for (int j = 0; j < 4; ++j) inv[j] = exp2f(-(float)((dl + j) & 31) * (13.287712379549449f / 32.0f)) * 0.15915494309189535f;
+#pragma unroll
+        for (int ai = 0; ai < 2; ++ai)
+#pragma unroll
+            for (int m = 0; m < 4; ++m) {
+                const int row = u.pm * BM + ai * HALF + wr * 64 + m * 16 + fr;
+                float cs[4], sn[4];
+#pragma unroll
+                for (int j = 0; j < 4; ++j) { cs[j] = 1.f; sn[j] = 0.f; }
+                if (rope) { const float pos = (wc < 2) ? (float)(row >> 6) : (float)(row & 63);
+#pragma unroll
+                    for (int j = 0; j < 4; ++j) { float rv = pos * inv[j]; rv -= floorf(rv); sn[j] = __builtin_amdgcn_sinf(rv); cs[j] = __builtin_amdgcn_cosf(rv); } }
+#pragma unroll
+                for (int bj = 0; bj < 2; ++bj) {
+                    const f32x4 pr = *(const LAS f32x4*)(xch + ((wr * 128 + ai * 64 + m * 16 + fr) * 8 + bj * 4));
+                    const float rstd = 1.0f / sqrtf(((pr[0] + pr[1]) + (pr[2] + pr[3])) * (1.0f / 128.0f) + EPS);
+                    const f32x4 x1 = acc[ai][bj][m][0] * rstd * ga, x2 = acc[ai][bj][m][1] * rstd * gb;
+                    float y1[4], y2[4];
+#pragma unroll
+                    for (int j = 0; j < 4; ++j) { y1[j] = x1[j] * cs[j] - x2[j] * sn[j]; y2[j] = x1[j] * sn[j] + x2[j] * cs[j]; }
+                    bf16_t* p = obase + (size_t)(ai * HALF + m * 16) * ldc + bj * HALF;
+                    u32x2 w1, w2; w1.x = cvt_pk_bf16(y1[0], y1[1]); w1.y = cvt_pk_bf16(y1[2], y1[3]); w2.x = cvt_pk_bf16(y2[0], y2[1]); w2.y = cvt_pk_bf16(y2[2], y2[3]);
+                    *(u32x2*)p = w1; *(u32x2*)(p + 64) = w2; }
+            }
+    }
+};
+
 template <class Epi, bool ALIGN_EPI, bool SP2>
 __device__ __forceinline__ void gemm_phase(LAS unsigned char* lds, const Gemm g, const Sched& S, const Epi& E) {
     const int tid = TID(), wid = __builtin_amdgcn_readfirstlane(tid >> 6), lane = tid & 63, wr = wid >> 2, wc = wid & 3, fr = lane & 15, fq = lane >> 4;
     const int K = g.K;
     unsigned voffA[2], voffB[2];
 #pragma unroll
-    for (int i = 0; i < 2; ++i) { int R, C; stage_rc(tid * 16 + i * 8192, R, C); const int Rb = Epi::PERM ? ((R & ~31) + perm32(R & 31)) : R;
+    for (int i = 0; i < 2; ++i) { int R, C; stage_rc(tid * 16 + i * 8192, R, C); const int Rb = Epi::PERM == 1 ? ((R & ~31) + perm32(R & 31)) : (Epi::PERM == 2 ? ((R & ~127) + permrope(R & 127)) : R);
         voffA[i] = (unsigned)(R * K + C) * 2u; voffB[i] = (unsigned)(Rb * K + C) * 2u; }
     const size_t kstep = (size_t)(BK * 2);
     const size_t hstep = (size_t)HALF * K * 2;
@@ -467,6 +519,10 @@
 }
 
 struct Args { const float* in[22]; float* out; unsigned char* ws; int ph_lo, ph_hi; };
+#define CAS __attribute__((address_space(4)))
+__device__ __forceinline__ const float* INP(int i) { const CAS char* k = (const CAS char*)__builtin_amdgcn_kernarg_segment_ptr(); asm volatile("" : "+s"(k)); return *(const float* const CAS*)(k + 8 * i); }
+__device__ __forceinline__ float* OUTP() { const CAS char* k = (const CAS char*)__builtin_amdgcn_kernarg_segment_ptr(); asm volatile("" : "+s"(k)); return *(float* const CAS*)(k + 8 * 22); }
+__device__ __forceinline__ unsigned char* WSP() { const CAS char* k = (const CAS char*)__builtin_amdgcn_kernarg_segment_ptr(); asm volatile("" : "+s"(k)); return *(unsigned char* const CAS*)(k + 8 * 23); }
 enum { I_X = 0, I_C, I_CTX, I_CCTX, I_ADAW, I_ADAB, I_NORMG, I_WG, I_WU, I_WD, I_ABIN, I_ABOUT, I_NAQG, I_NAKG, I_NABIAS, I_SWQG, I_SWKG, I_SINK, I_GIN, I_GOUT, I_GQG, I_GKG };
 
 __device__ __forceinline__ unsigned f2bf(float f) { unsigned u = __builtin_bit_cast(unsigned, f); return (u + 0x7fffu + ((u >> 16) & 1u)) >> 16; }
@@ -488,14 +544,14 @@
     const int tid = TID(), lane = tid & 63, wave = tid >> 6; const int bid = BID();
     float* sc = (float*)lds_g;
     float* red = sc + 4096;
-    for (int i = tid; i < DM; i += 512) { const float c = a.in[I_C][i]; sc[i] = c / (1.0f + __expf(-c)); const float cc = a.in[I_CCTX][i]; sc[DM + i] = cc / (1.0f + __expf(-cc)); }
+    for (int i = tid; i < DM; i += 512) { const float c = INP(I_C)[i]; sc[i] = c / (1.0f + __expf(-c)); const float cc = INP(I_CCTX)[i]; sc[DM + i] = cc / (1.0f + __expf(-cc)); }
     __syncthreads();
-    float* mod = (float*)(a.ws + WS_MOD);
+    float* mod = (float*)(WSP() + WS_MOD);
     for (int unit = bid; unit < 256; unit += G) {
         const int layer = unit >> 7, col0 = (unit & 127) * 144;
         f32x4 a1 = {0.f, 0.f, 0.f, 0.f}, a2 = {0.f, 0.f, 0.f, 0.f};
         if (lane < 36) {
-            const float* W = a.in[I_ADAW] + (size_t)layer * DM * NMODV + col0 + 4 * lane;
+            const float* W = INP(I_ADAW) + (size_t)layer * DM * NMODV + col0 + 4 * lane;
             for (int k = wave * 256; k < wave * 256 + 256; k += 8) {
                 f32x4 w[8];
 #pragma unroll
@@ -507,7 +563,7 @@
             for (int e = 0; e < 4; ++e) { red[(wave * 2 + 0) * 144 + 4 * lane + e] = a1[e]; red[(wave * 2 + 1) * 144 + 4 * lane + e] = a2[e]; }
         }
         __syncthreads();
-        if (tid < 288) { const int v = tid / 144, j = tid % 144; float s = a.in[I_ADAB][layer * NMODV + col0 + j];
+        if (tid < 288) { const int v = tid / 144, j = tid % 144; float s = INP(I_ADAB)[layer * NMODV + col0 + j];
 #pragma unroll
             for (int w = 0; w < 8; ++w) s += red[(w * 2 + v) * 144 + j];
             mod[(size_t)(layer * 2 + v) * NMODV + col0 + j] = s; }
@@ -519,21 +575,21 @@
     constexpr int I_D1 = (FF / 64) * (DM / 32);
     constexpr int I_GU = 8 * I_GU1, I_D = 4 * I_D1, I_ABI = (DM / 64) * (AB_IN / 32), I_SQ = (DM / 64) * (DM / 32), I_GI = (DM / 64) * (C_IN / 32);
     constexpr int NITEMS = I_GU + I_D + I_ABI + I_SQ + I_GI + I_SQ;
-    bf16_t* wgu = (bf16_t*)(a.ws + WS_WGU); bf16_t* wd = (bf16_t*)(a.ws + WS_WD);
+    bf16_t* wgu = (bf16_t*)(WSP() + WS_WGU); bf16_t* wd = (bf16_t*)(WSP() + WS_WD);
     for (int it = gw; it < NITEMS; it += NGW) {
         int r = it;
         if (r < I_GU) { const int q = r / I_GU1, lf = q >> 1, gu = q & 1; r -= q * I_GU1;
-            transpose_item((gu ? a.in[I_WU] : a.in[I_WG]) + (size_t)lf * DM * FF, DM, FF, wgu + (size_t)lf * WGU_ELEMS, 1 + gu, scr, r, lane); continue; }
+            transpose_item((gu ? INP(I_WU) : INP(I_WG)) + (size_t)lf * DM * FF, DM, FF, wgu + (size_t)lf * WGU_ELEMS, 1 + gu, scr, r, lane); continue; }
         r -= I_GU;
-        if (r < I_D) { const int lf = r / I_D1; r -= lf * I_D1; transpose_item(a.in[I_WD] + (size_t)lf * FF * DM, FF, DM, wd + (size_t)lf * WD_ELEMS, 0, scr, r, lane); continue; }
+        if (r < I_D) { const int lf = r / I_D1; r -= lf * I_D1; transpose_item(INP(I_WD) + (size_t)lf * FF * DM, FF, DM, wd + (size_t)lf * WD_ELEMS, 0, scr, r, lane); continue; }
         r -= I_D;
-        if (r < I_ABI) { transpose_item(a.in[I_ABIN], DM, AB_IN, (bf16_t*)(a.ws + WS_WABIN), 0, scr, r, lane); continue; }
+        if (r < I_ABI) { transpose_item(INP(I_ABIN), DM, AB_IN, (bf16_t*)(WSP() + WS_WABIN), 0, scr, r, lane); continue; }
         r -= I_ABI;
-        if (r < I_SQ) { transpose_item(a.in[I_ABOUT], DM, DM, (bf16_t*)(a.ws + WS_WABOUT), 0, scr, r, lane); continue; }
+        if (r < I_SQ) { transpose_item(INP(I_ABOUT), DM, DM, (bf16_t*)(WSP() + WS_WABOUT), 0, scr, r, lane); continue; }
         r -= I_SQ;
-        if (r < I_GI) { transpose_item(a.in[I_GIN], DM, C_IN, (bf16_t*)(a.ws + WS_WGIN), 0, scr, r, lane); continue; }
+        if (r < I_GI) { transpose_item(INP(I_GIN), DM, C_IN, (bf16_t*)(WSP() + WS_WGIN), 0, scr, r, lane); continue; }
         r -= I_GI;
-        transpose_item(a.in[I_GOUT], DM, DM, (bf16_t*)(a.ws + WS_WGOUT), 0, scr, r, lane);
+        transpose_item(INP(I_GOUT), DM, DM, (bf16_t*)(WSP() + WS_WGOUT), 0, scr, r, lane);
     }
 }
 
@@ -583,50 +639,15 @@
     }
 }
 
-__device__ __forceinline__ void qknorm_phase(const Args& a, int layer, int G, bf16_t* Pout) {
-    const int tid = TID(), lane = tid & 63, wave = tid >> 6, hw = lane >> 5, l5 = lane & 31;
-    const int gw = BID() * 8 + wave, NGW = G * 8;
-    bf16_t* P = (bf16_t*)(a.ws + WS_P); const int ld = layer == 0 ? AB_IN : C_IN;
-    const int npairs = layer == 0 ? 13 : 10;
-    const int d0 = 2 * l5, d1 = d0 + 1;
-    const float inv0 = exp2f(-(float)(d0 & 31) * (13.287712379549449f / 32.0f)), inv1 = exp2f(-(float)(d1 & 31) * (13.287712379549449f / 32.0f));
-    for (int row = gw; row < MT; row += NGW) {
-        const bool isctx = row >= SEQ;
-        const float pos = (l5 < 16) ? (float)(row >> 6) : (float)(row & 63);
-        float c0 = 1.f, s0 = 0.f, c1 = 1.f, s1 = 0.f;
-        if (!isctx) { float rv0 = pos * inv0 * 0.15915494309189535f, rv1 = pos * inv1 * 0.15915494309189535f; rv0 -= floorf(rv0); rv1 -= floorf(rv1);
-            s0 = __builtin_amdgcn_sinf(rv0); c0 = __builtin_amdgcn_cosf(rv0); s1 = __builtin_amdgcn_sinf(rv1); c1 = __builtin_amdgcn_cosf(rv1); }
-        bf16_t* prow = P + (size_t)row * ld; bf16_t* orow = Pout + (size_t)row * ld;
-        for (int it = 0; it < npairs; ++it) {
-            int slot = 2 * it + hw; const float* gain; bool rope;
-            if (layer == 0) { if (slot >= 24) slot += 8;
-                if (slot < 8) { gain = a.in[I_NAQG]; rope = false; } else if (slot < 16) { gain = a.in[I_SWQG]; rope = true; }
-                else if (slot < 24) { gain = a.in[I_NAKG]; rope = false; } else { gain = a.in[I_SWKG]; rope = true; } }
-            else { if (slot < 16) gain = a.in[I_GQG]; else gain = a.in[I_GKG]; rope = true; }
-            unsigned* p1 = (unsigned*)(prow + slot * 128 + d0); unsigned* p2 = (unsigned*)(prow + slot * 128 + 64 + d0);
-            const unsigned w1 = *p1, w2 = *p2;
-            float x10 = __uint_as_float(w1 << 16), x11 = __uint_as_float(w1 & 0xffff0000u), x20 = __uint_as_float(w2 << 16), x21 = __uint_as_float(w2 & 0xffff0000u);
-            float ss = x10 * x10 + x11 * x11 + x20 * x20 + x21 * x21;
-#pragma unroll
-            for (int o = 1; o < 32; o <<= 1) ss += __shfl_xor(ss, o);
-            const float rstd = 1.0f / sqrtf(ss * (1.0f / 128.0f) + EPS);
-            x10 = x10 * rstd * gain[d0]; x11 = x11 * rstd * gain[d1]; x20 = x20 * rstd * gain[64 + d0]; x21 = x21 * rstd * gain[64 + d1];
-            float y10 = x10, y11 = x11, y20 = x20, y21 = x21;
-            if (rope && !isctx) { y10 = x10 * c0 - x20 * s0; y20 = x10 * s0 + x20 * c0; y11 = x11 * c1 - x21 * s1; y21 = x11 * s1 + x21 * c1; }
-            *(unsigned*)(orow + slot * 128 + d0) = cvt_pk_bf16(y10, y11); *(unsigned*)(orow + slot * 128 + 64 + d0) = cvt_pk_bf16(y20, y21);
-        }
-    }
-}
-
 __device__ __forceinline__ void attn_phase0(const Args& a, unsigned char* lds_g, int G) {
-    bf16_t* P = (bf16_t*)(a.ws + WS_P); bf16_t* O = (bf16_t*)(a.ws + WS_O);
+    bf16_t* P = (bf16_t*)(WSP() + WS_P); bf16_t* O = (bf16_t*)(WSP() + WS_O);
     float* biasL = (float*)(lds_g + att::BIAS_OFF);
     const int tid0 = TID();
     for (int un = BID(); un < 528; un += G) {
         att::UnitP u; u.ldq = AB_IN; u.ldk = AB_IN; u.ldo = DM; u.sink_l2e = -INFINITY;
         if (un < 256) {
             const int h = un & 7, qb = un >> 3;
-            for (int i = tid0; i < 465; i += 512) biasL[i] = a.in[I_NABIAS][h * 465 + i] * att::INV_SCALE;
+            for (int i = tid0; i < 465; i += 512) biasL[i] = INP(I_NABIAS)[h * 465 + i] * att::INV_SCALE;
             __syncthreads();
             u.Q = P + (size_t)(256 * qb) * AB_IN + h * 128; u.K = P + (16 + h) * 128; u.V = P + (24 + h) * 128; u.O = O + (size_t)(256 * qb) * DM + h * 128;
             u.NT = 16; u.base_row = 0; u.qb = qb;
@@ -634,7 +655,7 @@
         } else if (un < 512) {
             const int hq = (un - 256) & 7, qb = (un - 256) >> 3, kvh = hq >> 2;
             u.Q = P + (size_t)(256 * qb) * AB_IN + (8 + hq) * 128; u.K = P + (32 + kvh) * 128; u.V = P + (34 + kvh) * 128; u.O = O + (size_t)(256 * qb) * DM + (8 + hq) * 128;
-            u.NT = 12; u.base_row = 0; u.qb = qb; u.sink_l2e = a.in[I_SINK][hq] * 1.4426950408889634f;
+            u.NT = 12; u.base_row = 0; u.qb = qb; u.sink_l2e = INP(I_SINK)[hq] * 1.4426950408889634f;
             att::attn_unit<att::SW, 1>(u, (char*)lds_g);
         } else {
             const int hh = un - 512;
@@ -642,14 +663,14 @@
             const bool nah = hh < 8; const int hq = nah ? 0 : hh - 8, kvh = hq >> 2;
             const int kslot = nah ? 16 + hh : 32 + kvh, vslot = nah ? 24 + hh : 34 + kvh;
             u.K = P + kslot * 128; u.V = P + vslot * 128;
-            const float sk = a.in[I_SINK][hq] * 1.4426950408889634f; u.sink_l2e = nah ? -INFINITY : sk;
+            const float sk = INP(I_SINK)[hq] * 1.4426950408889634f; u.sink_l2e = nah ? -INFINITY : sk;
             u.NT = 4; u.base_row = SEQ; u.qb = 0;
             att::attn_unit<att::DENSE, 2>(u, (char*)lds_g);
         }
     }
 }
 __device__ __forceinline__ void attn_phase1(const Args& a, unsigned char* lds_g, int G) {
-    bf16_t* P = (bf16_t*)(a.ws + WS_P); bf16_t* O = (bf16_t*)(a.ws + WS_O);
+    bf16_t* P = (bf16_t*)(WSP() + WS_P); bf16_t* O = (bf16_t*)(WSP() + WS_O);
     const int bid = BID();
     for (int i = 0;; ++i) {
         int un;
@@ -732,57 +753,57 @@
     volatile LAS unsigned* misc = (volatile LAS unsigned*)(lds3 + MISC_OFF);
     if (threadIdx.x < 2) misc[threadIdx.x] = 0u;
     __syncthreads();
-    XcdBarrier bar = xcd_barrier_post((unsigned*)(a.ws + WS_BAR), misc);
-    float* mod = (float*)(a.ws + WS_MOD);
-    float* xc = (float*)(a.ws + WS_XC); float* part = (float*)(a.ws + WS_PART);
-    bf16_t* H = (bf16_t*)(a.ws + WS_H); bf16_t* O = (bf16_t*)(a.ws + WS_O); bf16_t* P = (bf16_t*)(a.ws + WS_P); bf16_t* A = (bf16_t*)(a.ws + WS_A);
+    XcdBarrier bar = xcd_barrier_post((unsigned*)(WSP() + WS_BAR), misc);
+    float* mod = (float*)(WSP() + WS_MOD);
+    float* xc = (float*)(WSP() + WS_XC); float* part = (float*)(WSP() + WS_PART);
+    bf16_t* H = (bf16_t*)(WSP() + WS_H); bf16_t* O = (bf16_t*)(WSP() + WS_O); bf16_t* P = (bf16_t*)(WSP() + WS_P); bf16_t* A = (bf16_t*)(WSP() + WS_A);
     for (int ph = a.ph_lo; ph < a.ph_hi; ++ph) {
         if (ph == 0) { phase0(a, lds, G); if (REPMASK & 1) { __syncthreads(); phase0(a, lds, G); } }
         else {
-            const int layer = (ph - 1) / 11, sub = (ph - 1) % 11;
+            const int layer = (ph - 1) / 10, sub = (ph - 1) % 10;
             const float* mL = mod + (size_t)(layer * 2 + 0) * NMODV; const float* mC = mod + (size_t)(layer * 2 + 1) * NMODV;
             const bool with_ctx = layer == 0;
-            if (sub == 0 || sub == 3 || sub == 8) {
+            if (sub == 0 || sub == 3 || sub == 7) {
                 const int k = sub == 0 ? 0 : (sub == 3 ? 1 : 2);
                 const bool first = (ph == 1);
-                const float* xsrc = (ph <= 3) ? a.in[I_X] : a.out; float* xcopy = nullptr;
-                const float* csrc = first ? a.in[I_CTX] : xc;
+                const float* xsrc = (ph <= 3) ? INP(I_X) : OUTP(); float* xcopy = nullptr;
+                const float* csrc = first ? INP(I_CTX) : xc;
                 const bool upd_prev = (sub == 0 && layer == 1);
-                const int nsplit = (upd_prev || sub == 3) ? NSPLIT_DOWN : ((sub == 8) ? NSPLIT_OUT : 0);
+                const int nsplit = (upd_prev || sub == 3) ? NSPLIT_DOWN : ((sub == 7) ? NSPLIT_OUT : 0);
                 const float* cgate = upd_prev ? (mod + (size_t)(0 * 2 + 1) * NMODV + 8 * DM) : (sub == 3 ? mC + 2 * DM : mC + 5 * DM);
-                const float ccoef = (sub == 8) ? 1.0f : 0.5f;
-                const int nrows = (sub == 8 && !with_ctx) ? SEQ : MT;
-                modulate_phase(xsrc, xcopy, csrc, xc, part, nsplit, cgate, ccoef, a.in[I_NORMG] + (size_t)(layer * 3 + k) * DM,
+                const float ccoef = (sub == 7) ? 1.0f : 0.5f;
+                const int nrows = (sub == 7 && !with_ctx) ? SEQ : MT;
+                modulate_phase(xsrc, xcopy, csrc, xc, part, nsplit, cgate, ccoef, INP(I_NORMG) + (size_t)(layer * 3 + k) * DM,
                                mL + (3 * k) * DM, mL + (3 * k + 1) * DM, mC + (3 * k) * DM, mC + (3 * k + 1) * DM, H, nrows, G);
-                if (REPMASK & 64) modulate_phase(xsrc, nullptr, xc, nullptr, part, 0, cgate, ccoef, a.in[I_NORMG] + (size_t)(layer * 3 + k) * DM,
+                if (REPMASK & 64) modulate_phase(xsrc, nullptr, xc, nullptr, part, 0, cgate, ccoef, INP(I_NORMG) + (size_t)(layer * 3 + k) * DM,
                                mL + (3 * k) * DM, mL + (3 * k + 1) * DM, mC + (3 * k) * DM, mC + (3 * k + 1) * DM, H, nrows, G);
-            } else if (sub == 1 || sub == 9) {
+            } else if (sub == 1 || sub == 8) {
                 const int f = sub == 1 ? 0 : 1; const int nM = (f == 1 && !with_ctx) ? SEQ / 256 : MT / 256;
-                pg8::Gemm g{H, (const bf16_t*)(a.ws + WS_WGU) + (size_t)(layer * 2 + f) * WGU_ELEMS, DM};
+                pg8::Gemm g{H, (const bf16_t*)(WSP() + WS_WGU) + (size_t)(layer * 2 + f) * WGU_ELEMS, DM};
                 pg8::Sched S; S.init(nM, 2 * FF / 256, DM, G, BID(), 0, 0, 0);
                 pg8::EpiSwiGLU E{A, FF};
                 pg8::gemm_phase<pg8::EpiSwiGLU, true, true>(lds3, g, S, E);
                 if (REPMASK & 2) pg8::gemm_phase<pg8::EpiSwiGLU, true, true>(lds3, g, S, E);
-            } else if (sub == 2 || sub == 10) {
+            } else if (sub == 2 || sub == 9) {
                 const int f = sub == 2 ? 0 : 1; const bool ctxrows = !(f == 1 && !with_ctx);
-                pg8::Gemm g{A, (const bf16_t*)(a.ws + WS_WD) + (size_t)(layer * 2 + f) * WD_ELEMS, FF};
+                pg8::Gemm g{A, (const bf16_t*)(WSP() + WS_WD) + (size_t)(layer * 2 + f) * WD_ELEMS, FF};
                 pg8::Sched S; S.init(SEQ / 256, DM / 256, FF, G, BID(), ctxrows ? NSPLIT_DOWN : 0, NT_SPLIT_DOWN, SEQ / 256);
-                pg8::EpiResid E{(ph == 3) ? a.in[I_X] : (const float*)a.out, a.out, mL + (f == 0 ? 2 : 8) * DM, 0.5f, part};
+                pg8::EpiResid E{(ph == 3) ? INP(I_X) : (const float*)OUTP(), OUTP(), mL + (f == 0 ? 2 : 8) * DM, 0.5f, part};
                 pg8::gemm_phase<pg8::EpiResid, true, true>(lds3, g, S, E);
                 if (REPMASK & 256) { pg8::EpiResid E2{(const float*)P, (float*)P, mL + (f == 0 ? 2 : 8) * DM, 0.5f, part}; pg8::gemm_phase<pg8::EpiResid, true, true>(lds3, g, S, E2); }
             } else if (sub == 4) {
                 const int N = layer == 0 ? AB_IN : C_IN;
-                pg8::Gemm g{H, (const bf16_t*)(a.ws + (layer == 0 ? WS_WABIN : WS_WGIN)), DM};
+                pg8::Gemm g{H, (const bf16_t*)(WSP() + (layer == 0 ? WS_WABIN : WS_WGIN)), DM};
                 pg8::Sched S; S.init(MT / 256, N / 256, DM, G, BID(), 0, 0, 0);
-                pg8::EpiBf16 E{P, N};
-                pg8::gemm_phase<pg8::EpiBf16, true, true>(lds3, g, S, E);
-                if (REPMASK & 16) pg8::gemm_phase<pg8::EpiBf16, true, true>(lds3, g, S, E);
-            } else if (sub == 5) { qknorm_phase(a, layer, G, P); if (REPMASK & 128) qknorm_phase(a, layer, G, A); }
-            else if (sub == 6) { if (layer == 0) { attn_phase0(a, lds, G); if (REPMASK & 32) attn_phase0(a, lds, G); } else { attn_phase1(a, lds, G); if (REPMASK & 4) attn_phase1(a, lds, G); } }
-            else if (sub == 7) {
-                pg8::Gemm g{O, (const bf16_t*)(a.ws + (layer == 0 ? WS_WABOUT : WS_WGOUT)), DM};
+                pg8::EpiQK E{P, N, layer, layer == 0 ? INP(I_NAQG) : INP(I_GQG), layer == 0 ? INP(I_SWQG) : INP(I_GKG), INP(I_NAKG), INP(I_SWKG), (LAS float*)(lds3 + XCH_OFF)};
+                pg8::gemm_phase<pg8::EpiQK, true, true>(lds3, g, S, E);
+                if (REPMASK & 16) pg8::gemm_phase<pg8::EpiQK, true, true>(lds3, g, S, E);
+            }
+            else if (sub == 5) { if (layer == 0) { attn_phase0(a, lds, G); if (REPMASK & 32) attn_phase0(a, lds, G); } else { attn_phase1(a, lds, G); if (REPMASK & 4) attn_phase1(a, lds, G); } }
+            else if (sub == 6) {
+                pg8::Gemm g{O, (const bf16_t*)(WSP() + (layer == 0 ? WS_WABOUT : WS_WGOUT)), DM};
                 pg8::Sched S; S.init(SEQ / 256, DM / 256, DM, G, BID(), with_ctx ? NSPLIT_OUT : 0, NT_SPLIT_OUT, SEQ / 256);
-                pg8::EpiResid E{a.out, a.out, mL + 5 * DM, 1.0f, part};
+                pg8::EpiResid E{OUTP(), OUTP(), mL + 5 * DM, 1.0f, part};
                 pg8::gemm_phase<pg8::EpiResid, true, true>(lds3, g, S, E);
                 if (REPMASK & 512) { pg8::EpiResid E2{(const float*)A, (float*)A, mL + 5 * DM, 1.0f, part}; pg8::gemm_phase<pg8::EpiResid, true, true>(lds3, g, S, E2); }
             }
```
